# Kernel tuning notes

Hardware: AMD Instinct MI355X
Metric: run time of the kernel (lower is better)

The kernel has to match this reference:

```python
"""Hybrid parallel-head-group decoder (HGRN2 | gated DeltaNet | Mamba-2 SSD | retention), one inference step over DEPTH layers.

Each layer: h = h + W_out[l] @ concat_g( gate_g * mixer_g(RMSNorm(h)) ), where all four head groups read columns of ONE
combined input projection W_in[l]. A final RMSNorm follows the last layer. 16 learned meta tokens are prepended to every
prompt sequence (positions 0..15) and dropped from y_prompt; sample sequences already hold them in their recurrent state.

Inputs:
  x_prompt       (BATCH, SEQ, D_MODEL)
  x_sample       (DEC_BATCH, DEC_SEQ, D_MODEL)      tokens at positions PAST_LEN .. PAST_LEN+DEC_SEQ-1
  state_hgrn     (DEPTH, DEC_BATCH, HG_HEADS, HEAD_DIM, HEAD_DIM)   HGRN2 state S (forget/key dim, value dim)
  state_gdn      (DEPTH, DEC_BATCH, GDN_HEADS, HEAD_DIM, HEAD_DIM)  gated-delta state S (key dim, value dim)
  state_gdn_conv (DEPTH, DEC_BATCH, CONV_W-1, GDN_CONV_DIM)         last CONV_W-1 pre-conv q/k/v rows
  state_ssd      (DEPTH, DEC_BATCH, SSD_HEADS, SSD_STATE, HEAD_DIM) SSD state h (state dim, head dim)
  state_ssd_conv (DEPTH, DEC_BATCH, CONV_W-1, SSD_CONV_DIM)         last CONV_W-1 pre-conv x/B/C rows
  state_ret      (DEPTH, DEC_BATCH, RET_HEADS, HEAD_DIM, HEAD_DIM)  retention state (key dim, value dim)
  followed by the weights (per-layer arrays stacked on a leading DEPTH axis).
Returns the tuple
  (y_prompt (BATCH, SEQ, D_MODEL), y_sample (DEC_BATCH, DEC_SEQ, D_MODEL),
   new_hgrn_p, new_gdn_p, new_gdn_conv_p, new_ssd_p, new_ssd_conv_p, new_ret_p,   shapes as the state inputs with BATCH
   new_hgrn_s, new_gdn_s, new_gdn_conv_s, new_ssd_s, new_ssd_conv_s, new_ret_s)   shapes as the state inputs (DEC_BATCH)
"""
import math
import jax, jax.numpy as jnp
from jax import lax
import numpy as np

D_MODEL = 1024
BATCH = 8
SEQ = 2048
DEPTH = 4
DEC_BATCH = 128
DEC_SEQ = 1
PAST_LEN = 16384

N_MIXERS = 4
MIX_W = D_MODEL
GROUP_W = MIX_W // N_MIXERS
HEAD_DIM = 64
HG_HEADS = GROUP_W // HEAD_DIM
GDN_HEADS = GROUP_W // HEAD_DIM
SSD_HEADS = GROUP_W // HEAD_DIM
RET_HEADS = GROUP_W // HEAD_DIM
SSD_GROUPS = 2
SSD_STATE = 128
CONV_W = 4
GDN_CONV_DIM = 3 * GROUP_W
SSD_CONV_DIM = GROUP_W + 2 * SSD_GROUPS * SSD_STATE
N_META = 16
CHUNK = 64
ROPE_BASE = 10000.0
EPS = 1e-6
TINY = 1e-30
DT_MIN = 1e-3
DT_MAX = 1e-1
QK_SCALE = HEAD_DIM ** -0.5
IN_SIZES = (GROUP_W, GROUP_W, GROUP_W, GROUP_W,
            GDN_CONV_DIM, GROUP_W, GDN_HEADS, GDN_HEADS,
            SSD_CONV_DIM, GROUP_W, SSD_HEADS,
            GROUP_W, GROUP_W, GROUP_W, GROUP_W)
IN_DIM = sum(IN_SIZES)
F32 = jnp.float32


def group_rms_norm(x, w, groups):
    b, t, width = x.shape
    xg = x.astype(F32).reshape(b, t, groups, width // groups)
    xg = xg * lax.rsqrt(jnp.mean(xg * xg, axis=-1, keepdims=True) + EPS)
    return xg.reshape(b, t, width) * w


def rms_norm(x, w):
    return group_rms_norm(x, w, 1)


def group_norm(x, w, bias, groups):
    b, t, width = x.shape
    xg = x.astype(F32).reshape(b, t, groups, width // groups)
    mu = jnp.mean(xg, axis=-1, keepdims=True)
    xc = xg - mu
    xg = xc * lax.rsqrt(jnp.mean(xc * xc, axis=-1, keepdims=True) + EPS)
    return xg.reshape(b, t, width) * w + bias


def l2_normalize(x):
    return x * lax.rsqrt(jnp.sum(x * x, axis=-1, keepdims=True) + EPS)


def to_heads(x, n):
    b, t, w = x.shape
    return x.reshape(b, t, n, w // n).transpose(0, 2, 1, 3)


def from_heads(o):
    b, h, t, d = o.shape
    return o.transpose(0, 2, 1, 3).reshape(b, t, h * d)


def to_chunks(a):
    b, h, t = a.shape[:3]
    return jnp.moveaxis(a.reshape(b, h, t // CHUNK, CHUNK, *a.shape[3:]), 2, 0)


def from_chunks(o):
    o = jnp.moveaxis(o, 0, 2)
    return o.reshape(o.shape[0], o.shape[1], -1, o.shape[-1])


def masked_exp(diff, mask):
    return jnp.where(mask, jnp.exp(jnp.where(mask, diff, 0.0)), 0.0)


def causal_conv(u, ctx, w, b=None):
    full = jnp.concatenate([ctx.astype(u.dtype), u], axis=1)
    y = lax.conv_general_dilated(full, w[:, None, :].astype(u.dtype), window_strides=(1,), padding='VALID',
                                 dimension_numbers=('NWC', 'WIO', 'NWC'), feature_group_count=u.shape[-1])
    if b is not None:
        y = y + b
    return y, full[:, full.shape[1] - (CONV_W - 1):]


def rotary(x, pos):
    half = x.shape[-1] // 2
    inv_freq = 1.0 / (ROPE_BASE ** jnp.linspace(0.0, 1.0, half, dtype=F32))
    ang = pos[:, None] * inv_freq[None, :]
    cos, sin = jnp.cos(ang), jnp.sin(ang)
    x1, x2 = x[..., :half], x[..., half:]
    return jnp.concatenate([x1 * cos - x2 * sin, x2 * cos + x1 * sin], axis=-1)


def chunk_scalar_decay(S, xs):
    q, k, v, g = xs
    c = g.shape[-1]
    G = jnp.cumsum(g, axis=-1)
    causal = jnp.tril(jnp.ones((c, c), bool))
    decay = masked_exp(G[..., :, None] - G[..., None, :], causal)
    scores = jnp.einsum('bhik,bhjk->bhij', q, k) * decay
    o = (jnp.einsum('bhij,bhjv->bhiv', scores, v)
         + jnp.einsum('bhik,bhkv->bhiv', q * jnp.exp(G)[..., None], S))
    g_last = G[..., -1:]
    S_new = (jnp.exp(g_last)[..., None] * S
             + jnp.einsum('bhjk,bhjv->bhkv', k * jnp.exp(g_last - G)[..., None], v))
    return S_new, o


def step_scalar_decay(S, xs):
    q, k, v, g = xs
    S = jnp.exp(g)[..., None, None] * S + k[..., :, None] * v[..., None, :]
    return S, jnp.einsum('bhk,bhkv->bhv', q, S)


def chunk_vector_decay(S, xs):
    q, k, v, g = xs
    c = g.shape[2]
    G = jnp.cumsum(g, axis=2)
    causal = jnp.tril(jnp.ones((c, c), bool))
    diff = G[:, :, :, None, :] - G[:, :, None, :, :]
    decay = masked_exp(diff, causal[:, :, None])
    scores = jnp.einsum('bhik,bhjk,bhijk->bhij', q, k, decay)
    o = (jnp.einsum('bhij,bhjv->bhiv', scores, v)
         + jnp.einsum('bhik,bhkv->bhiv', q * jnp.exp(G), S))
    g_last = G[:, :, -1]
    S_new = (jnp.exp(g_last)[..., None] * S
             + jnp.einsum('bhjk,bhjv->bhkv', k * jnp.exp(g_last[:, :, None] - G), v))
    return S_new, o


def step_vector_decay(S, xs):
    q, k, v, g = xs
    S = jnp.exp(g)[..., None] * S + k[..., :, None] * v[..., None, :]
    return S, jnp.einsum('bhk,bhkv->bhv', q, S)


def chunk_gated_delta(S, xs):
    q, k, v, g, beta = xs
    c = g.shape[-1]
    G = jnp.cumsum(g, axis=-1)
    causal = jnp.tril(jnp.ones((c, c), bool))
    strict = jnp.tril(jnp.ones((c, c), bool), -1)
    decay = masked_exp(G[..., :, None] - G[..., None, :], causal)
    m = jnp.where(strict, jnp.einsum('bhik,bhjk->bhij', k, k) * decay * beta[..., :, None], 0.0)
    lhs = jnp.eye(c, dtype=m.dtype) + m
    rhs = jnp.concatenate([v * beta[..., None], k * (beta * jnp.exp(G))[..., None]], axis=-1)
    sol = lax.linalg.triangular_solve(lhs, rhs, left_side=True, lower=True, unit_diagonal=True)
    dv = v.shape[-1]
    u = sol[..., :dv] - jnp.einsum('bhik,bhkv->bhiv', sol[..., dv:], S)
    qk = jnp.einsum('bhik,bhjk->bhij', q, k) * decay
    o = (jnp.einsum('bhik,bhkv->bhiv', q * jnp.exp(G)[..., None], S)
         + jnp.einsum('bhij,bhjv->bhiv', qk, u))
    g_last = G[..., -1:]
    S_new = (jnp.exp(g_last)[..., None] * S
             + jnp.einsum('bhjk,bhjv->bhkv', k * jnp.exp(g_last - G)[..., None], u))
    return S_new, o


def step_gated_delta(S, xs):
    q, k, v, g, beta = xs
    S = jnp.exp(g)[..., None, None] * S
    u = beta[..., None] * (v - jnp.einsum('bhk,bhkv->bhv', k, S))
    S = S + k[..., :, None] * u[..., None, :]
    return S, jnp.einsum('bhk,bhkv->bhv', q, S)


def run_mixer(chunk_fn, step_fn, args, S0, prompt):
    if prompt:
        S, o_meta = chunk_fn(S0, tuple(a[:, :, :N_META] for a in args))
        S, o = lax.scan(chunk_fn, S, tuple(to_chunks(a[:, :, N_META:]) for a in args))
        return S, jnp.concatenate([o_meta, from_chunks(o)], axis=2)
    S, o = lax.scan(step_fn, S0, tuple(jnp.moveaxis(a, 2, 0) for a in args))
    return S, jnp.moveaxis(o, 0, 2)


def mixer(hn, pos, w_in_l, lb, hgrn_norm_w_l, gdn_conv_w_l, gdn_a_log_l, gdn_dt_bias_l, gdn_norm_w_l,
          ssd_conv_w_l, ssd_conv_b_l, ssd_a_log_l, ssd_dt_bias_l, ssd_d_l, ssd_norm_w_l,
          ret_norm_w_l, ret_norm_b_l, w_out_l,
          s_hgrn, s_gdn, gdn_ctx, s_ssd, ssd_ctx, s_ret, prompt):
    bsz, t, _ = hn.shape
    proj = jnp.einsum('btd,de->bte', hn, w_in_l)
    offsets = [int(o) for o in np.cumsum(IN_SIZES)[:-1]]
    (a_q, a_f, a_i, a_z, b_qkv, b_z, b_a, b_b, c_xbc, c_z, c_dt,
     d_q, d_k, d_v, d_z) = jnp.split(proj, offsets, axis=-1)

    a_k = (1.0 - lb) * jax.nn.sigmoid(-a_f)
    log_f = jnp.log(jnp.maximum(lb + (1.0 - lb) * jax.nn.sigmoid(a_f), TINY))
    s_hgrn, o_a = run_mixer(chunk_vector_decay, step_vector_decay,
                            (to_heads(jax.nn.silu(a_q), HG_HEADS) * QK_SCALE, to_heads(a_k, HG_HEADS),
                             to_heads(a_i, HG_HEADS), to_heads(log_f, HG_HEADS)), s_hgrn, prompt)
    y_a = group_rms_norm(from_heads(o_a), hgrn_norm_w_l, HG_HEADS) * jax.nn.silu(a_z)

    b_conv, gdn_ctx = causal_conv(b_qkv, gdn_ctx, gdn_conv_w_l)
    b_q, b_k, b_v = jnp.split(jax.nn.silu(b_conv), 3, axis=-1)
    b_g = jnp.swapaxes(-jnp.exp(gdn_a_log_l) * jax.nn.softplus(b_a + gdn_dt_bias_l), 1, 2)
    b_beta = jnp.swapaxes(jax.nn.sigmoid(b_b), 1, 2)
    s_gdn, o_b = run_mixer(chunk_gated_delta, step_gated_delta,
                           (l2_normalize(to_heads(b_q, GDN_HEADS)) * QK_SCALE, l2_normalize(to_heads(b_k, GDN_HEADS)),
                            to_heads(b_v, GDN_HEADS), b_g, b_beta), s_gdn, prompt)
    y_b = group_rms_norm(from_heads(o_b), gdn_norm_w_l, GDN_HEADS) * jax.nn.silu(b_z)

    c_conv, ssd_ctx = causal_conv(c_xbc, ssd_ctx, ssd_conv_w_l, ssd_conv_b_l)
    c_x, c_b, c_c = jnp.split(jax.nn.silu(c_conv), [GROUP_W, GROUP_W + SSD_GROUPS * SSD_STATE], axis=-1)
    dt_h = jnp.swapaxes(jax.nn.softplus(c_dt + ssd_dt_bias_l), 1, 2)
    x_h = to_heads(c_x, SSD_HEADS)
    b_h = jnp.repeat(to_heads(c_b, SSD_GROUPS), SSD_HEADS // SSD_GROUPS, axis=1)
    c_h = jnp.repeat(to_heads(c_c, SSD_GROUPS), SSD_HEADS // SSD_GROUPS, axis=1)
    s_ssd, o_c = run_mixer(chunk_scalar_decay, step_scalar_decay,
                           (c_h, b_h, x_h * dt_h[..., None], dt_h * (-jnp.exp(ssd_a_log_l))[:, None]),
                           s_ssd, prompt)
    o_c = o_c + ssd_d_l[:, None, None] * x_h
    y_c = group_rms_norm(from_heads(o_c) * jax.nn.silu(c_z), ssd_norm_w_l, SSD_GROUPS)

    ret_log_decay = jnp.log1p(-jnp.exp2(-5.0 - jnp.arange(RET_HEADS, dtype=F32)))
    ret_g = jnp.broadcast_to(ret_log_decay[None, :, None], (bsz, RET_HEADS, t))
    s_ret, o_d = run_mixer(chunk_scalar_decay, step_scalar_decay,
                           (rotary(to_heads(d_q, RET_HEADS), pos), rotary(to_heads(d_k, RET_HEADS), pos) * QK_SCALE,
                            to_heads(d_v, RET_HEADS), ret_g), s_ret, prompt)
    y_d = group_norm(from_heads(o_d), ret_norm_w_l, ret_norm_b_l, RET_HEADS) * jax.nn.silu(d_z)

    y = jnp.concatenate([y_a, y_b, y_c, y_d], axis=-1)
    out = jnp.einsum('bte,ed->btd', y, w_out_l)
    return out, (s_hgrn, s_gdn, gdn_ctx, s_ssd, ssd_ctx, s_ret)


def zero_states(bsz):
    return (jnp.zeros((bsz, HG_HEADS, HEAD_DIM, HEAD_DIM), F32),
            jnp.zeros((bsz, GDN_HEADS, HEAD_DIM, HEAD_DIM), F32),
            jnp.zeros((bsz, CONV_W - 1, GDN_CONV_DIM), F32),
            jnp.zeros((bsz, SSD_HEADS, SSD_STATE, HEAD_DIM), F32),
            jnp.zeros((bsz, CONV_W - 1, SSD_CONV_DIM), F32),
            jnp.zeros((bsz, RET_HEADS, HEAD_DIM, HEAD_DIM), F32))


def stack_states(states, i, like):
    return jnp.stack([s[i] for s in states]).astype(like.dtype)


def setup_inputs(seed: int = 0) -> dict:
    key = jax.random.key(seed)
    ks = jax.random.split(key, 28)

    def nrm(k, shape, scale):
        return scale * jax.random.normal(k, shape, F32)

    def gain(k, shape):
        return 1.0 + 0.05 * jax.random.normal(k, shape, F32)

    def a_log(k, n):
        return jnp.log(jax.random.uniform(k, (DEPTH, n), F32, 1.0, 16.0))

    def dt_bias(k, n):
        dt = jnp.exp(jax.random.uniform(k, (DEPTH, n), F32, math.log(DT_MIN), math.log(DT_MAX)))
        return dt + jnp.log(-jnp.expm1(-dt))

    return {
        'x_prompt': nrm(ks[0], (BATCH, SEQ, D_MODEL), 1.0),
        'x_sample': nrm(ks[1], (DEC_BATCH, DEC_SEQ, D_MODEL), 1.0),
        'state_hgrn': nrm(ks[2], (DEPTH, DEC_BATCH, HG_HEADS, HEAD_DIM, HEAD_DIM), 0.5),
        'state_gdn': nrm(ks[3], (DEPTH, DEC_BATCH, GDN_HEADS, HEAD_DIM, HEAD_DIM), 0.5),
        'state_gdn_conv': nrm(ks[4], (DEPTH, DEC_BATCH, CONV_W - 1, GDN_CONV_DIM), 1.0),
        'state_ssd': nrm(ks[5], (DEPTH, DEC_BATCH, SSD_HEADS, SSD_STATE, HEAD_DIM), 0.5),
        'state_ssd_conv': nrm(ks[6], (DEPTH, DEC_BATCH, CONV_W - 1, SSD_CONV_DIM), 1.0),
        'state_ret': nrm(ks[7], (DEPTH, DEC_BATCH, RET_HEADS, HEAD_DIM, HEAD_DIM), 2.0),
        'meta_tokens': nrm(ks[8], (N_META, D_MODEL), 1.0),
        'norm_w': gain(ks[9], (DEPTH, D_MODEL)),
        'w_in': nrm(ks[10], (DEPTH, D_MODEL, IN_DIM), D_MODEL ** -0.5),
        'hgrn_lb_logits': nrm(ks[11], (DEPTH, GROUP_W), 0.5),
        'hgrn_norm_w': gain(ks[12], (DEPTH, GROUP_W)),
        'gdn_conv_w': nrm(ks[13], (DEPTH, CONV_W, GDN_CONV_DIM), CONV_W ** -0.5),
        'gdn_a_log': a_log(ks[14], GDN_HEADS),
        'gdn_dt_bias': dt_bias(ks[15], GDN_HEADS),
        'gdn_norm_w': gain(ks[16], (DEPTH, GROUP_W)),
        'ssd_conv_w': nrm(ks[17], (DEPTH, CONV_W, SSD_CONV_DIM), CONV_W ** -0.5),
        'ssd_conv_b': nrm(ks[18], (DEPTH, SSD_CONV_DIM), 0.02),
        'ssd_a_log': a_log(ks[19], SSD_HEADS),
        'ssd_dt_bias': dt_bias(ks[20], SSD_HEADS),
        'ssd_d': gain(ks[21], (DEPTH, SSD_HEADS)),
        'ssd_norm_w': gain(ks[22], (DEPTH, GROUP_W)),
        'ret_norm_w': gain(ks[23], (DEPTH, GROUP_W)),
        'ret_norm_b': nrm(ks[24], (DEPTH, GROUP_W), 0.02),
        'w_out': nrm(ks[25], (DEPTH, MIX_W, D_MODEL), MIX_W ** -0.5),
        'final_norm_w': gain(ks[26], (D_MODEL,)),
    }


def reference(x_prompt, x_sample, state_hgrn, state_gdn, state_gdn_conv, state_ssd, state_ssd_conv, state_ret,
              meta_tokens, norm_w, w_in, hgrn_lb_logits, hgrn_norm_w, gdn_conv_w, gdn_a_log, gdn_dt_bias, gdn_norm_w,
              ssd_conv_w, ssd_conv_b, ssd_a_log, ssd_dt_bias, ssd_d, ssd_norm_w, ret_norm_w, ret_norm_b,
              w_out, final_norm_w):
    bsz = x_prompt.shape[0]
    lb_w = jax.nn.softmax(hgrn_lb_logits.astype(F32), axis=0)
    lb_all = jnp.maximum(jnp.cumsum(lb_w, axis=0) - lb_w[0], 0.0)

    meta = jnp.broadcast_to(meta_tokens.astype(F32)[None], (bsz, N_META, D_MODEL))
    hp = jnp.concatenate([meta, x_prompt.astype(F32)], axis=1)
    hs = x_sample.astype(F32)
    pos_p = jnp.arange(hp.shape[1], dtype=F32)
    pos_s = PAST_LEN + jnp.arange(hs.shape[1], dtype=F32)

    st_p, st_s = [], []
    for l in range(DEPTH):
        lw = (w_in[l], lb_all[l], hgrn_norm_w[l], gdn_conv_w[l], gdn_a_log[l], gdn_dt_bias[l], gdn_norm_w[l],
              ssd_conv_w[l], ssd_conv_b[l], ssd_a_log[l], ssd_dt_bias[l], ssd_d[l], ssd_norm_w[l],
              ret_norm_w[l], ret_norm_b[l], w_out[l])
        dp, sp = mixer(rms_norm(hp, norm_w[l]), pos_p, *lw, *zero_states(bsz), True)
        hp = hp + dp
        past = tuple(a[l].astype(F32) for a in (state_hgrn, state_gdn, state_gdn_conv,
                                                 state_ssd, state_ssd_conv, state_ret))
        ds, ss = mixer(rms_norm(hs, norm_w[l]), pos_s, *lw, *past, False)
        hs = hs + ds
        st_p.append(sp)
        st_s.append(ss)

    y_prompt = rms_norm(hp[:, N_META:], final_norm_w).astype(x_prompt.dtype)
    y_sample = rms_norm(hs, final_norm_w).astype(x_sample.dtype)
    return (y_prompt, y_sample,
            stack_states(st_p, 0, state_hgrn), stack_states(st_p, 1, state_gdn),
            stack_states(st_p, 2, state_gdn_conv), stack_states(st_p, 3, state_ssd),
            stack_states(st_p, 4, state_ssd_conv), stack_states(st_p, 5, state_ret),
            stack_states(st_s, 0, state_hgrn), stack_states(st_s, 1, state_gdn),
            stack_states(st_s, 2, state_gdn_conv), stack_states(st_s, 3, state_ssd),
            stack_states(st_s, 4, state_ssd_conv), stack_states(st_s, 5, state_ret))
```

## Files before the change

### kernel.hip

```cpp
#include <hip/hip_runtime.h>
#include <hip/hip_cooperative_groups.h>
#include <cstdio>
#include <cstdint>

#define LAS __attribute__((address_space(3)))
typedef unsigned short bf16_t;
typedef short bf16x8 __attribute__((ext_vector_type(8)));
typedef float f32x4 __attribute__((ext_vector_type(4)));
typedef unsigned u32x4 __attribute__((ext_vector_type(4)));
typedef unsigned u32x2 __attribute__((ext_vector_type(2)));

constexpr int DM = 1024, NB = 8, SEQ = 2048, DEPTH = 4, DECB = 128, NMETA = 16, TP = SEQ + NMETA;
constexpr int MP = NB * TP;
constexpr int MROWS = MP + DECB;
constexpr int IN_DIM = 4108, NBIG = 4096, NSM = 12;
constexpr int PASTLEN = 16384;
constexpr float EPSF = 1e-6f;
constexpr int PC_AQ = 0, PC_AF = 256, PC_AI = 512, PC_AZ = 768, PC_BQKV = 1024, PC_BZ = 1792, PC_CXBC = 2048, PC_CZ = 2816, PC_DQ = 3072, PC_DK = 3328, PC_DV = 3584, PC_DZ = 3840;

constexpr size_t WS_BAR = 0;
constexpr size_t WS_WINT = 16384;
constexpr size_t WS_WOUTT = WS_WINT + (size_t)NBIG * DM * 2;
constexpr size_t WS_WSM = WS_WOUTT + (size_t)DM * DM * 2;
constexpr size_t WS_LB = WS_WSM + (size_t)DEPTH * NSM * DM * 4;
constexpr size_t WS_ROT = WS_LB + (size_t)DEPTH * 256 * 4;
constexpr size_t ROT_BYTES = ((size_t)(TP + 1) * 64 * 4 + 255) / 256 * 256;
constexpr size_t WS_H = WS_ROT + ROT_BYTES;
constexpr size_t WS_HB = WS_H + (size_t)MROWS * DM * 4;
constexpr size_t WS_RS = WS_HB + (size_t)MROWS * DM * 2;
constexpr size_t WS_PSM = WS_RS + (size_t)MROWS * 4;
constexpr size_t WS_PROJ = WS_PSM + (size_t)MROWS * NSM * 4;
constexpr size_t WS_Y = WS_PROJ + (size_t)MROWS * NBIG * 2;
constexpr size_t WS_E = WS_Y + (size_t)MROWS * DM * 2;
constexpr size_t WS_END = WS_E + (size_t)NB * 33 * 4 * 41728;

constexpr size_t O_YP = 0;
constexpr size_t O_YS = O_YP + (size_t)NB * SEQ * DM;
constexpr size_t O_HGRN_P = O_YS + (size_t)DECB * DM;
constexpr size_t O_GDN_P = O_HGRN_P + (size_t)DEPTH * NB * 4 * 64 * 64;
constexpr size_t O_GCONV_P = O_GDN_P + (size_t)DEPTH * NB * 4 * 64 * 64;
constexpr size_t O_SSD_P = O_GCONV_P + (size_t)DEPTH * NB * 3 * 768;
constexpr size_t O_SCONV_P = O_SSD_P + (size_t)DEPTH * NB * 4 * 128 * 64;
constexpr size_t O_RET_P = O_SCONV_P + (size_t)DEPTH * NB * 3 * 768;
constexpr size_t O_HGRN_S = O_RET_P + (size_t)DEPTH * NB * 4 * 64 * 64;
constexpr size_t O_GDN_S = O_HGRN_S + (size_t)DEPTH * DECB * 4 * 64 * 64;
constexpr size_t O_GCONV_S = O_GDN_S + (size_t)DEPTH * DECB * 4 * 64 * 64;
constexpr size_t O_SSD_S = O_GCONV_S + (size_t)DEPTH * DECB * 3 * 768;
constexpr size_t O_SCONV_S = O_SSD_S + (size_t)DEPTH * DECB * 4 * 128 * 64;
constexpr size_t O_RET_S = O_SCONV_S + (size_t)DEPTH * DECB * 3 * 768;
constexpr size_t O_END = O_RET_S + (size_t)DEPTH * DECB * 4 * 64 * 64;

struct Params {
    const float* x_prompt; const float* x_sample;
    const float* st_hgrn; const float* st_gdn; const float* st_gconv; const float* st_ssd; const float* st_sconv; const float* st_ret;
    const float* meta; const float* norm_w; const float* w_in; const float* lb_logits; const float* hgrn_norm_w;
    const float* gdn_conv_w; const float* gdn_a_log; const float* gdn_dt_bias; const float* gdn_norm_w;
    const float* ssd_conv_w; const float* ssd_conv_b; const float* ssd_a_log; const float* ssd_dt_bias; const float* ssd_d; const float* ssd_norm_w;
    const float* ret_norm_w; const float* ret_norm_b; const float* w_out; const float* final_norm_w;
    float* out; unsigned char* ws;
};

__device__ __forceinline__ float bf2f(bf16_t b) { return __uint_as_float(((unsigned)b) << 16); }
__device__ __forceinline__ bf16_t f2bf(float f) { unsigned u = __float_as_uint(f); u += 0x7FFFu + ((u >> 16) & 1u); return (bf16_t)(u >> 16); }
__device__ __forceinline__ unsigned pack_bf2(float lo, float hi) { return (unsigned)f2bf(lo) | ((unsigned)f2bf(hi) << 16); }
__device__ __forceinline__ float sigmoid_f(float x) { return 1.0f / (1.0f + __expf(-x)); }
__device__ __forceinline__ float silu_f(float x) { return x / (1.0f + __expf(-x)); }
__device__ __forceinline__ float softplus_f(float x) { return x > 20.0f ? x : log1pf(__expf(x)); }
__device__ __forceinline__ int opaque_tid() { int t = threadIdx.x; asm volatile("" : "+v"(t)); return t; }
__device__ __forceinline__ float lane_xor(float v, int k, int lane) { return __int_as_float(__builtin_amdgcn_ds_bpermute((lane ^ k) << 2, __float_as_int(v))); }
__device__ __forceinline__ float lane_up(float v, int k, int lane) { return __int_as_float(__builtin_amdgcn_ds_bpermute(((lane - k) & 63) << 2, __float_as_int(v))); }
__device__ __forceinline__ float wave_sum(float v, int lane) {
#pragma unroll
    for (int o = 32; o > 0; o >>= 1) v += lane_xor(v, o, lane);
    return v;
}


#define XB_TMO      128
#define XB_XCNT(j)  (256  + 64 * (j))
#define XB_XSUB(j)  (1280 + 64 * (j))
#define XB_XGEN(j)  (2304 + 64 * (j))
#define XB_TOP      3328
#define XB_TOPGEN   3392
#define XCD_BAR_WORDS 3456
#define XB_SPIN_CAP (1u << 22)
__device__ __forceinline__ unsigned xb_ld(unsigned* p)              { return __hip_atomic_load(p, __ATOMIC_RELAXED, __HIP_MEMORY_SCOPE_AGENT); }
__device__ __forceinline__ unsigned xb_add(unsigned* p, unsigned v) { return __hip_atomic_fetch_add(p, v, __ATOMIC_RELAXED, __HIP_MEMORY_SCOPE_AGENT); }
__device__ __forceinline__ unsigned xb_xcc_id() { return (unsigned)__builtin_amdgcn_s_getreg((3 << 11) | 20) & 0xFu; }
#define XB_SPIN(cond, bar) do { unsigned _sp = 0; while (cond) { __builtin_amdgcn_s_sleep(1); \
    if ((++_sp & 255u) == 0u) { if (xb_ld(&(bar)[XB_TMO])) break; if (_sp > XB_SPIN_CAP) { atomicAdd(&(bar)[XB_TMO], 1u); break; } } } } while (0)
struct XcdBarrier { unsigned* bar; unsigned x; volatile LAS unsigned* st; };
__device__ __forceinline__ XcdBarrier xcd_barrier_post(unsigned* bar, volatile LAS unsigned* st) {
    XcdBarrier b; b.bar = bar; b.x = xb_xcc_id(); b.st = st;
    if (threadIdx.x == 0) (void)xb_add(&bar[XB_XCNT(b.x)], 1u);
    return b;
}
__device__ __forceinline__ void xcd_barrier_complete(unsigned* bar, unsigned x, unsigned& nloc, unsigned& nx) {
    const unsigned G = gridDim.x * gridDim.y * gridDim.z;
    unsigned sum, cnt, mine, sp = 0u;
    for (;;) {
        sum = 0u; cnt = 0u; mine = 0u;
#pragma unroll
        for (unsigned j = 0; j < 16; ++j) { const unsigned c = xb_ld(&bar[XB_XCNT(j)]); sum += c; cnt += (c > 0u) ? 1u : 0u; mine = (j == x) ? c : mine; }
        if (sum == G) break;
        __builtin_amdgcn_s_sleep(1);
        if ((++sp & 255u) == 0u) { if (xb_ld(&bar[XB_TMO])) break; if (sp > XB_SPIN_CAP) { atomicAdd(&bar[XB_TMO], 1u); break; } }
    }
    nloc = mine > 0u ? mine : 1u; nx = cnt > 0u ? cnt : 1u;
}
__device__ __forceinline__ void xcd_barrier(const XcdBarrier& b0) {
    asm volatile("s_waitcnt vmcnt(0)" ::: "memory");
    __syncthreads();
    if (threadIdx.x == 0) {
        XcdBarrier b = b0; { unsigned x = xb_xcc_id(); asm volatile("" : "+s"(x)); b.x = x; }
        unsigned* bar = b.bar;
        __builtin_amdgcn_s_waitcnt(0);
        unsigned nloc = b.st[0], nx = b.st[1];
        if (nloc == 0u) { xcd_barrier_complete(bar, b.x, nloc, nx); b.st[0] = nloc; b.st[1] = nx; }
        const unsigned old = xb_add(&bar[XB_XSUB(b.x)], 1u);
        const unsigned gen = old / nloc;
        if (old + 1u == (gen + 1u) * nloc) {
            __builtin_amdgcn_fence(__ATOMIC_RELEASE, "agent");
            asm volatile("s_waitcnt vmcnt(0)" ::: "memory");
            const unsigned og = xb_add(&bar[XB_TOP], 1u);
            const unsigned tg = og / nx;
            if (og + 1u == (tg + 1u) * nx) xb_add(&bar[XB_TOPGEN], 1u);
            else XB_SPIN(xb_ld(&bar[XB_TOPGEN]) == tg, bar);
            __builtin_amdgcn_fence(__ATOMIC_ACQUIRE, "agent");
            xb_add(&bar[XB_XGEN(b.x)], 1u);
            asm volatile("s_waitcnt vmcnt(0)" ::: "memory");
        } else {
            XB_SPIN(xb_ld(&bar[XB_XGEN(b.x)]) == gen, bar);
            __builtin_amdgcn_fence(__ATOMIC_ACQUIRE, "agent");
            asm volatile("s_waitcnt vmcnt(0)" ::: "memory");
        }
    }
    __syncthreads();
}

namespace pg8 {
constexpr int BM = 256, BK = 64, HALF = 128, HTB = HALF * BK * 2, STAGE_BYTES = 8 * HTB, NXCD = 8, WGM = 8;
__host__ __device__ __forceinline__ int lds_byte(int r, int c) { const int st = (r >> 4) * 2 + (c >> 5), rr = r & 15, cc = c & 31, ob = rr * 64 + cc * 2; return st * 1024 + (ob ^ (((ob >> 9) & 1) << 5)); }
__host__ __device__ __forceinline__ void stage_rc(int b, int& R, int& C) { const int st = b / 1024, sb = b % 1024, swz = sb ^ (((sb >> 9) & 1) << 5); R = (st >> 1) * 16 + swz / 64; C = (st & 1) * 32 + (swz % 64) / 2; }
__host__ __device__ __forceinline__ int perm32(int rho) { const int n = rho >> 4, i = rho & 15; return 8 * (i >> 2) + 4 * n + (i & 3); }
struct Unit { int pm, pn; };
struct Gemm { const bf16_t* A; const bf16_t* Bt; int M, N, K; };
struct StaticOrder {
    int nM, nN, nwg, G, c;
    __host__ __device__ void init(int M, int N, int G_, int c_) { nM = M / BM; nN = N / BM; nwg = nM * nN; G = G_; c = c_; }
    __host__ __device__ bool next(int i, Unit& u) const {
        const long L = (long)i * G + c; if (L >= nwg) return false;
        int wgid = (int)L; { const int q = nwg / NXCD, r = nwg % NXCD, xcd = wgid % NXCD, off = wgid / NXCD; wgid = (xcd < r ? xcd * (q + 1) : r * (q + 1) + (xcd - r) * q) + off; }
        const int nig = WGM * nN, gid = wgid / nig, fm = gid * WGM, gsz = (nM - fm) < WGM ? (nM - fm) : WGM;
        u.pm = fm + ((wgid % nig) % gsz); u.pn = (wgid % nig) / gsz; return true;
    }
    __device__ __forceinline__ void a_ready(const Unit&) const {}
    __device__ __forceinline__ void done(const Unit&) const {}
};
typedef float f32x2_t __attribute__((ext_vector_type(2)));
typedef __bf16 bf16x2n_t __attribute__((ext_vector_type(2)));
__device__ __forceinline__ unsigned cvt_pk_bf16(float lo, float hi) { const f32x2_t f = {lo, hi}; return __builtin_bit_cast(unsigned, __builtin_convertvector(f, bf16x2n_t)); }

struct EpiProj {
    static constexpr bool PERM = true, AFTER_DRAIN = false;
    bf16_t* O; int ldc; const float* rs;
    __device__ __forceinline__ void operator()(const f32x4 (&acc)[2][2][4][2], const Unit& u, int wr, int wc, int fr, int fq) const {
        const int row0 = u.pm * BM + wr * 64 + fr; const int col0 = u.pn * BM + wc * 32 + 8 * fq;
#pragma unroll
        for (int ai = 0; ai < 2; ++ai)
#pragma unroll
            for (int m = 0; m < 4; ++m) { const int row = row0 + ai * HALF + m * 16; const float s = rs[row]; bf16_t* rowp = O + (size_t)row * ldc + col0;
#pragma unroll
                for (int bj = 0; bj < 2; ++bj) { const f32x4 v0 = acc[ai][bj][m][0] * s, v1 = acc[ai][bj][m][1] * s;
                    u32x4 w; w.x = cvt_pk_bf16(v0[0], v0[1]); w.y = cvt_pk_bf16(v0[2], v0[3]); w.z = cvt_pk_bf16(v1[0], v1[1]); w.w = cvt_pk_bf16(v1[2], v1[3]);
                    *(u32x4*)(rowp + bj * HALF) = w; } }
    }
};
struct EpiResid {
    static constexpr bool PERM = false, AFTER_DRAIN = false;
    float* C; int ldc;
    __device__ __forceinline__ void operator()(const f32x4 (&acc)[2][2][4][2], const Unit& u, int wr, int wc, int fr, int fq) const {
        const int row0 = u.pm * BM + wr * 64 + fr, col0 = u.pn * BM + wc * 32 + 4 * fq;
#pragma unroll
        for (int ai = 0; ai < 2; ++ai)
#pragma unroll
            for (int m = 0; m < 4; ++m) { float* rowp = C + (size_t)(row0 + ai * HALF + m * 16) * ldc + col0;
#pragma unroll
                for (int bj = 0; bj < 2; ++bj)
#pragma unroll
                    for (int n = 0; n < 2; ++n) { f32x4* p = (f32x4*)(rowp + bj * HALF + n * 16); *p = *p + acc[ai][bj][m][n]; } }
    }
};

template <class Epi, class Sched>
__device__ __forceinline__ void gemm_phase(LAS unsigned char* lds, const Gemm g, const Sched& S, const Epi& E) {
    const int tid = opaque_tid(), wid = __builtin_amdgcn_readfirstlane(tid >> 6), lane = tid & 63, wr = wid >> 2, wc = wid & 3, fr = lane & 15, fq = lane >> 4;
    const int K = g.K, nt = K / BK;
    unsigned voffA[2], voffB[2];
#pragma unroll
    for (int i = 0; i < 2; ++i) { int R, C; stage_rc(tid * 16 + i * 8192, R, C); const int Rb = Epi::PERM ? ((R & ~31) + perm32(R & 31)) : R;
        voffA[i] = (unsigned)(R * K + C) * 2u; voffB[i] = (unsigned)(Rb * K + C) * 2u; }
    const size_t kstep = (size_t)(BK * 2);
    const size_t hstep = (size_t)HALF * K * 2;
    const size_t tstep = 2 * hstep;
    const unsigned ldsw = (unsigned)wid * 1024u;
    const int aoff = lds_byte(wr * 64 + fr, fq * 8), boff = lds_byte(wc * 32 + fr, fq * 8);
#define PG8_SA(b, h) (((b) * 2 + (h)) * HTB)
#define PG8_SB(b, h) ((4 + (b) * 2 + (h)) * HTB)
#define PG8_STAGE(bufoff, gbase, voff) do { _Pragma("unroll") for (int _i = 0; _i < 2; ++_i) \
        __builtin_amdgcn_global_load_lds((const unsigned*)((const char*)(gbase) + (voff)[_i]), (LAS unsigned*)(lds + (bufoff) + ldsw + _i * 8192), 16, 0, 0); } while (0)
#define PG8_LDA(dst, b, h) do { _Pragma("unroll") for (int m = 0; m < 4; ++m) _Pragma("unroll") for (int k = 0; k < 2; ++k) dst[m][k] = *(const LAS bf16x8*)(lds + PG8_SA(b, h) + aoff + m * 2048 + k * 1024); } while (0)
#define PG8_LDB(dst, b, h) do { _Pragma("unroll") for (int n = 0; n < 2; ++n) _Pragma("unroll") for (int k = 0; k < 2; ++k) dst[n][k] = *(const LAS bf16x8*)(lds + PG8_SB(b, h) + boff + n * 2048 + k * 1024); } while (0)
#define PG8_MMA(ai, bj, At, Bt) do { __builtin_amdgcn_s_setprio(1); _Pragma("unroll") for (int m = 0; m < 4; ++m) _Pragma("unroll") for (int n = 0; n < 2; ++n) _Pragma("unroll") for (int k = 0; k < 2; ++k) \
        acc[ai][bj][m][n] = __builtin_amdgcn_mfma_f32_16x16x32_bf16(Bt[n][k], At[m][k], acc[ai][bj][m][n], 0, 0, 0); __builtin_amdgcn_s_setprio(0); } while (0)
#define PG8_WAIT_V(n) asm volatile("s_waitcnt vmcnt(" #n ")" ::: "memory")
#define PG8_WAIT_L(n) asm volatile("s_waitcnt lgkmcnt(" #n ")" ::: "memory")
#define PG8_BAR __builtin_amdgcn_s_barrier()
#define PG8_SCHED __builtin_amdgcn_sched_barrier(0)
    Unit cur, nxt; int ui = 0;
    if (!S.next(0, cur)) return;
    f32x4 acc[2][2][4][2];
#pragma unroll
    for (int a = 0; a < 2; ++a)
#pragma unroll
        for (int b = 0; b < 2; ++b)
#pragma unroll
            for (int m = 0; m < 4; ++m)
#pragma unroll
                for (int n = 0; n < 2; ++n) acc[a][b][m][n] = (f32x4){0.f, 0.f, 0.f, 0.f};
    bf16x8 At[4][2], B0[2][2], B1[2][2];
    const char* cA = (const char*)g.A + (size_t)cur.pm * tstep; const char* cB = (const char*)g.Bt + (size_t)cur.pn * tstep;
    S.a_ready(cur);
    PG8_STAGE(PG8_SB(0, 0), cB, voffB); PG8_STAGE(PG8_SA(0, 0), cA, voffA); PG8_STAGE(PG8_SB(0, 1), cB + hstep, voffB); PG8_STAGE(PG8_SA(0, 1), cA + hstep, voffA);
    if (wr == 1) PG8_BAR;
    PG8_WAIT_V(4); PG8_BAR;
    PG8_STAGE(PG8_SB(1, 0), cB + kstep, voffB); PG8_STAGE(PG8_SA(1, 0), cA + kstep, voffA); PG8_STAGE(PG8_SB(1, 1), cB + hstep + kstep, voffB);
    PG8_WAIT_V(6); PG8_BAR;
    for (;;) {
        const bool has_next = S.next(ui + 1, nxt);
        const char* nA = has_next ? (const char*)g.A + (size_t)nxt.pm * tstep : cA; const char* nB = has_next ? (const char*)g.Bt + (size_t)nxt.pn * tstep : cB;
        for (int t = 0; t < nt; t += 2) {
            const bool last = (t == nt - 2);
            const char* a1 = cA + (size_t)(t + 1) * kstep;
            const char* a2 = last ? nA : cA + (size_t)(t + 2) * kstep; const char* b2 = last ? nB : cB + (size_t)(t + 2) * kstep;
            const char* a3 = a2 + kstep; const char* b3 = b2 + kstep;
            if (last && has_next) S.a_ready(nxt);
            PG8_LDB(B0, 0, 0); PG8_SCHED; PG8_LDA(At, 0, 0); PG8_STAGE(PG8_SA(1, 1), a1 + hstep, voffA);
            PG8_WAIT_L(8); PG8_BAR; PG8_WAIT_L(0); PG8_MMA(0, 0, At, B0); PG8_BAR; PG8_SCHED;
            PG8_LDB(B1, 0, 1); PG8_STAGE(PG8_SB(0, 0), b2, voffB);
            PG8_BAR; PG8_WAIT_L(0); PG8_MMA(0, 1, At, B1); PG8_BAR;
            PG8_LDA(At, 0, 1); PG8_STAGE(PG8_SA(0, 0), a2, voffA);
            PG8_BAR; PG8_WAIT_L(0); PG8_MMA(1, 0, At, B0); PG8_BAR; PG8_SCHED;
            PG8_STAGE(PG8_SB(0, 1), b2 + hstep, voffB);
            PG8_WAIT_V(6); PG8_BAR; PG8_MMA(1, 1, At, B1); PG8_BAR;
            PG8_LDB(B0, 1, 0); PG8_SCHED; PG8_LDA(At, 1, 0); PG8_STAGE(PG8_SA(0, 1), a2 + hstep, voffA);
            PG8_WAIT_L(8); PG8_BAR; PG8_WAIT_L(0); PG8_MMA(0, 0, At, B0); PG8_BAR; PG8_SCHED;
            PG8_LDB(B1, 1, 1); PG8_STAGE(PG8_SB(1, 0), b3, voffB);
            PG8_BAR; PG8_WAIT_L(0); PG8_MMA(0, 1, At, B1); PG8_BAR;
            PG8_LDA(At, 1, 1); PG8_STAGE(PG8_SA(1, 0), a3, voffA);
            PG8_BAR; PG8_WAIT_L(0); PG8_MMA(1, 0, At, B0); PG8_BAR; PG8_SCHED;
            PG8_STAGE(PG8_SB(1, 1), b3 + hstep, voffB);
            PG8_WAIT_V(6); PG8_BAR; PG8_MMA(1, 1, At, B1); PG8_BAR;
        }
        if constexpr (!Epi::AFTER_DRAIN) { E(acc, cur, wr, wc, fr, fq); S.done(cur); }
        if (!has_next) break;
#pragma unroll
        for (int a = 0; a < 2; ++a)
#pragma unroll
            for (int b = 0; b < 2; ++b)
#pragma unroll
                for (int m = 0; m < 4; ++m)
#pragma unroll
                    for (int n = 0; n < 2; ++n) acc[a][b][m][n] = (f32x4){0.f, 0.f, 0.f, 0.f};
        cur = nxt; cA = nA; cB = nB; ++ui;
    }
    PG8_WAIT_V(0);
    if (wr == 0) PG8_BAR;
    PG8_BAR;
#undef PG8_SA
#undef PG8_SB
#undef PG8_STAGE
#undef PG8_LDA
#undef PG8_LDB
#undef PG8_MMA
#undef PG8_WAIT_V
#undef PG8_WAIT_L
#undef PG8_BAR
#undef PG8_SCHED
}
}

__device__ __forceinline__ int win_col(int n) { return n < 2048 ? n : (n < 3072 ? n + 8 : n + 12); }
__device__ __forceinline__ int win_smcol(int j) { return j < 8 ? 2048 + j : 3080 + (j - 8); }

__device__ __forceinline__ void convert_weights(const Params& p, int l_in, int l_out, LAS float* tile  , int tid, int blk, int nblk) {
    const int tiles_in = l_in >= 0 ? 64 * 16 : 0, tiles_out = l_out >= 0 ? 16 * 16 : 0;
    for (int t = blk; t < tiles_in + tiles_out; t += nblk) {
        const float* src; bf16_t* dst; int ld, n0, k0; const float* scale;
        if (t < tiles_in) { n0 = (t / 16) * 64; k0 = (t % 16) * 64; src = p.w_in + (size_t)l_in * DM * IN_DIM + win_col(n0); ld = IN_DIM; dst = (bf16_t*)(p.ws + WS_WINT); scale = p.norm_w + l_in * DM; }
        else { const int r = t - tiles_in; n0 = (r / 16) * 64; k0 = (r % 16) * 64; src = p.w_out + (size_t)l_out * DM * DM + n0; ld = DM; dst = (bf16_t*)(p.ws + WS_WOUTT); scale = nullptr; }
        __syncthreads();
#pragma unroll
        for (int n_ = 0; n_ < 8; ++n_) { const int e = tid + 512 * n_; const int kk = e >> 6, nn = e & 63; float v = src[(size_t)(k0 + kk) * ld + nn]; if (scale) v *= scale[k0 + kk]; tile[kk * 65 + nn] = v; }
        __syncthreads();
#pragma unroll
        for (int n_ = 0; n_ < 4; ++n_) { const int e = tid + 512 * n_; const int nn = e >> 5, kp = (e & 31) * 2; const unsigned w = pack_bf2(tile[kp * 65 + nn], tile[(kp + 1) * 65 + nn]);
            *(unsigned*)(dst + (size_t)(n0 + nn) * DM + k0 + kp) = w; }
    }
    __syncthreads();
}

__device__ void ph_prep(const Params& p_in, LAS unsigned char* lds_in, int blk, int nblk) {
    Params p = p_in; asm volatile("" : "+s"(p.ws), "+s"(p.out));
    LAS unsigned char* lds = lds_in; asm volatile("" : "+s"(lds));

    const int tid = opaque_tid();
    LAS float* tile = (LAS float*)lds;
    convert_weights(p, 0, 0, tile, tid, blk, nblk);
    for (int e = blk * 512 + tid; e < DEPTH * NSM * DM; e += nblk * 512) { const int l = e / (NSM * DM), r = e % (NSM * DM), j = r / DM, k = r % DM;
        ((float*)(p.ws + WS_WSM))[e] = p.w_in[(size_t)l * DM * IN_DIM + (size_t)k * IN_DIM + win_smcol(j)] * p.norm_w[l * DM + k]; }
    for (int c = blk * 512 + tid; c < 256; c += nblk * 512) { float lg[DEPTH], mx = -1e30f;
#pragma unroll
        for (int l = 0; l < DEPTH; ++l) { lg[l] = p.lb_logits[l * 256 + c]; mx = fmaxf(mx, lg[l]); }
        float s = 0.f;
#pragma unroll
        for (int l = 0; l < DEPTH; ++l) { lg[l] = expf(lg[l] - mx); s += lg[l]; }
        float cum = 0.f; const float w0 = lg[0] / s;
#pragma unroll
        for (int l = 0; l < DEPTH; ++l) { cum += lg[l] / s; ((float*)(p.ws + WS_LB))[l * 256 + c] = fmaxf(cum - w0, 0.f); } }
    for (int e = blk * 512 + tid; e < (TP + 1) * 32; e += nblk * 512) { const int pi = e >> 5, i = e & 31; const double pos = pi < TP ? (double)pi : (double)PASTLEN;
        const float invf = (float)(1.0 / pow(10000.0, (double)((float)i / 31.0f)));
        const double rev = pos * (double)invf * 0.15915494309189535; const float fr = (float)(rev - rint(rev));
        ((float*)(p.ws + WS_ROT))[e * 2 + 0] = __builtin_amdgcn_cosf(fr); ((float*)(p.ws + WS_ROT))[e * 2 + 1] = __builtin_amdgcn_sinf(fr); }
    float* h = (float*)(p.ws + WS_H);
    for (int e = blk * 512 + tid; e < MROWS * (DM / 4); e += nblk * 512) { const int row = e >> 8, c4 = (e & 255) * 4; const float* src;
        if (row < MP) { const int b = row / TP, t = row % TP; src = t < NMETA ? p.meta + t * DM : p.x_prompt + ((size_t)b * SEQ + (t - NMETA)) * DM; } else src = p.x_sample + (size_t)(row - MP) * DM;
        *(f32x4*)(h + (size_t)row * DM + c4) = *(const f32x4*)(src + c4); }
}

__device__ void ph_rownorm(const Params& p_in, int layer, int blk, int nblk) {
    Params p = p_in; asm volatile("" : "+s"(p.ws), "+s"(p.out));

    const int tid = opaque_tid(), wid = tid >> 6, lane = tid & 63;
    const float* h = (const float*)(p.ws + WS_H); bf16_t* hb = (bf16_t*)(p.ws + WS_HB); float* rs = (float*)(p.ws + WS_RS); float* psm = (float*)(p.ws + WS_PSM);
    const float* wsm = (const float*)(p.ws + WS_WSM) + (size_t)layer * NSM * DM;
    for (int row = blk * 8 + wid; row < MROWS; row += nblk * 8) {
        f32x4 v[4]; float ss = 0.f;
#pragma unroll
        for (int j = 0; j < 4; ++j) { v[j] = *(const f32x4*)(h + (size_t)row * DM + j * 256 + lane * 4); ss += v[j][0] * v[j][0] + v[j][1] * v[j][1] + v[j][2] * v[j][2] + v[j][3] * v[j][3]; }
        ss = wave_sum(ss, lane); const float r = rsqrtf(ss * (1.0f / DM) + EPSF);
#pragma unroll
        for (int j = 0; j < 4; ++j) { u32x2 w; w.x = pack_bf2(v[j][0], v[j][1]); w.y = pack_bf2(v[j][2], v[j][3]); *(u32x2*)(hb + (size_t)row * DM + j * 256 + lane * 4) = w; }
        float mine = 0.f;
        for (int q = 0; q < NSM; ++q) { float d = 0.f;
#pragma unroll
            for (int j = 0; j < 4; ++j) { const f32x4 w = *(const f32x4*)(wsm + q * DM + j * 256 + lane * 4); d += v[j][0] * w[0] + v[j][1] * w[1] + v[j][2] * w[2] + v[j][3] * w[3]; }
            d = wave_sum(d, lane); if (lane == q) mine = d * r; }
        if (lane < NSM) psm[(size_t)row * NSM + lane] = mine;
        if (lane == 0) rs[row] = r;
    }
}

__device__ void ph_gemm_in(const Params& p_in, int layer, LAS unsigned char* lds_in, int blk, int nblk) {
    Params p = p_in; asm volatile("" : "+s"(p.ws), "+s"(p.out));
    LAS unsigned char* lds = lds_in; asm volatile("" : "+s"(lds));

    pg8::Gemm g{(const bf16_t*)(p.ws + WS_HB), (const bf16_t*)(p.ws + WS_WINT), MROWS, NBIG, DM};
    pg8::StaticOrder S; S.init(MROWS, NBIG, nblk, blk);
    pg8::EpiProj E{(bf16_t*)(p.ws + WS_PROJ), NBIG, (const float*)(p.ws + WS_RS)};
    pg8::gemm_phase<pg8::EpiProj, pg8::StaticOrder>(lds, g, S, E);
}
__device__ void ph_gemm_out(const Params& p_in, int layer, LAS unsigned char* lds_in, int blk, int nblk) {
    Params p = p_in; asm volatile("" : "+s"(p.ws), "+s"(p.out));
    LAS unsigned char* lds = lds_in; asm volatile("" : "+s"(lds));

    pg8::Gemm g{(const bf16_t*)(p.ws + WS_Y), (const bf16_t*)(p.ws + WS_WOUTT), MROWS, DM, DM};
    pg8::StaticOrder S; S.init(MROWS, DM, nblk, blk);
    pg8::EpiResid E{(float*)(p.ws + WS_H), DM};
    pg8::gemm_phase<pg8::EpiResid, pg8::StaticOrder>(lds, g, S, E);
}

constexpr int TB = 16;
struct MixLds {
    static constexpr int QS = 0, KS = QS + TB * 128, VS = KS + TB * 128, DS = VS + TB * 128, ZS = DS + TB * 128, XS = ZS + TB * 128, OS = XS + TB * 128, BS = OS + TB * 128, SC = BS + TB * 2, END = SC + TB * 2;
};

struct SeqInfo { int row0, T, dec, b; };
__device__ __forceinline__ SeqInfo seq_info(int s) { SeqInfo q; if (s < NB) { q.row0 = s * TP; q.T = TP; q.dec = 0; q.b = s; } else { q.row0 = MP + (s - NB); q.T = 1; q.dec = 1; q.b = s - NB; } return q; }

__device__ __forceinline__ float preconv(const bf16_t* proj, const SeqInfo& q, int t, int col, const float* ctx  , int ch) {
    if (t >= 0) return bf2f(proj[(size_t)(q.row0 + t) * NBIG + col]);
    return ctx ? ctx[(3 + t) * 768 + ch] : 0.f;
}

template <int DK, int NV, bool DELTA, bool VECDEC>
__device__ __forceinline__ void recur_batch(float (&S)[DK / (64 / NV)], LAS float* L, int nb, int wid, int lane) {
    constexpr int KQ = 64 / NV, KR = DK / KQ, DVT = 8 * NV;
    const int kq = lane / NV, vv = lane % NV, vcol = wid * NV + vv, hh = vcol >> 6;
    for (int t = 0; t < nb; ++t) {
        float kk[KR], qq[KR];
#pragma unroll
        for (int i = 0; i < KR; ++i) { kk[i] = L[MixLds::KS + t * 128 + kq * KR + i]; qq[i] = L[MixLds::QS + t * 128 + kq * KR + i]; }
        const float v = L[MixLds::VS + t * 128 + vcol];
        if (DELTA) {
            const float dec = L[MixLds::DS + t * 128 + hh]; float pk = 0.f;
#pragma unroll
            for (int i = 0; i < KR; ++i) { S[i] *= dec; pk += kk[i] * S[i]; }
#pragma unroll
            for (int o = NV; o < 64; o <<= 1) pk += lane_xor(pk, o, lane);
            const float u = L[MixLds::BS + t] * (v - pk);
#pragma unroll
            for (int i = 0; i < KR; ++i) S[i] += kk[i] * u;
        } else if (VECDEC) {
#pragma unroll
            for (int i = 0; i < KR; ++i) S[i] = L[MixLds::DS + t * 128 + kq * KR + i] * S[i] + kk[i] * v;
        } else {
            const float dec = L[MixLds::DS + t * 128 + hh];
#pragma unroll
            for (int i = 0; i < KR; ++i) S[i] = dec * S[i] + kk[i] * v;
        }
        float po = 0.f;
#pragma unroll
        for (int i = 0; i < KR; ++i) po += qq[i] * S[i];
#pragma unroll
        for (int o = NV; o < 64; o <<= 1) po += lane_xor(po, o, lane);
        if (kq == 0) L[MixLds::OS + t * 128 + vcol] = po;
    }
    (void)DVT;
}

template <int MIX>
__device__ void mixer_item(const Params& p, int layer, int s, int hu  , LAS float* L) {
    constexpr int DK = MIX == 2 ? 128 : 64, NV = MIX == 2 ? 16 : 8, KQ = 64 / NV, KR = DK / KQ, DVT = 8 * NV;
    const int tid = opaque_tid(), wid = tid >> 6, lane = tid & 63;
    const SeqInfo q = seq_info(s);
    const bf16_t* proj = (const bf16_t*)(p.ws + WS_PROJ); const float* psm = (const float*)(p.ws + WS_PSM); bf16_t* y = (bf16_t*)(p.ws + WS_Y);
    const float* lb = (const float*)(p.ws + WS_LB) + layer * 256; const float* rot = (const float*)(p.ws + WS_ROT);
    const int kq = lane / NV, vv = lane % NV, vcol = wid * NV + vv, hh = vcol >> 6;
    const int head = MIX == 2 ? hu * 2 + hh : hu;
    const float* ctx = nullptr; const float* cw = nullptr;
    if (MIX == 1) { cw = p.gdn_conv_w + (size_t)layer * 4 * 768; if (q.dec) ctx = p.st_gconv + ((size_t)layer * DECB + q.b) * 3 * 768; }
    if (MIX == 2) { cw = p.ssd_conv_w + (size_t)layer * 4 * 768; if (q.dec) ctx = p.st_sconv + ((size_t)layer * DECB + q.b) * 3 * 768; }
    float S[KR];
    {
        const float* st = MIX == 0 ? p.st_hgrn : MIX == 1 ? p.st_gdn : MIX == 2 ? p.st_ssd : p.st_ret;
#pragma unroll
        for (int i = 0; i < KR; ++i) S[i] = q.dec ? st[(((size_t)layer * DECB + q.b) * 4 + head) * DK * 64 + (size_t)(kq * KR + i) * 64 + (vcol & 63)] : 0.f;
    }
    float hc0 = 0.f, hc1 = 0.f;
    if (MIX == 1) { hc0 = -__expf(p.gdn_a_log[layer * 4 + hu]); hc1 = p.gdn_dt_bias[layer * 4 + hu]; }
    if (MIX == 3) { hc0 = 1.0f - exp2f(-5.0f - (float)hu); }

    for (int t0 = 0; t0 < q.T; t0 += TB) {
        const int nb = min(TB, q.T - t0);
        __syncthreads();
        if (MIX == 0) {
            for (int e = tid; e < nb * 64; e += 512) { const int t = e >> 6, d = e & 63, c = hu * 64 + d; const bf16_t* pr = proj + (size_t)(q.row0 + t0 + t) * NBIG;
                const float aq = bf2f(pr[PC_AQ + c]), af = bf2f(pr[PC_AF + c]), ai = bf2f(pr[PC_AI + c]), az = bf2f(pr[PC_AZ + c]), l_ = lb[c];
                L[MixLds::QS + t * 128 + d] = silu_f(aq) * 0.125f; L[MixLds::KS + t * 128 + d] = (1.0f - l_) * sigmoid_f(-af); L[MixLds::DS + t * 128 + d] = l_ + (1.0f - l_) * sigmoid_f(af);
                L[MixLds::VS + t * 128 + d] = ai; L[MixLds::ZS + t * 128 + d] = az; }
        } else if (MIX == 1) {
            for (int e = tid; e < nb * 192; e += 512) { const int t = e / 192, r = e % 192, part = r >> 6, d = r & 63, ch = part * 256 + hu * 64 + d, col = PC_BQKV + ch; const int tt = t0 + t;
                float a = 0.f;
#pragma unroll
                for (int j = 0; j < 4; ++j) a += cw[j * 768 + ch] * preconv(proj, q, tt - 3 + j, col, ctx, ch);
                a = silu_f(a);
                L[(part == 0 ? MixLds::QS : part == 1 ? MixLds::KS : MixLds::VS) + t * 128 + d] = a; }
            for (int e = tid; e < nb * 64; e += 512) { const int t = e >> 6, d = e & 63; L[MixLds::ZS + t * 128 + d] = bf2f(proj[(size_t)(q.row0 + t0 + t) * NBIG + PC_BZ + hu * 64 + d]); }
            if (tid < nb) { const float* ps = psm + (size_t)(q.row0 + t0 + tid) * NSM; const float g = hc0 * softplus_f(ps[hu] + hc1);
                L[MixLds::DS + tid * 128 + 0] = __expf(g); L[MixLds::BS + tid] = sigmoid_f(ps[4 + hu]); }
            __syncthreads();
            if (tid < nb * 2) { const int t = tid >> 1, which = tid & 1; const LAS float* src = L + (which ? MixLds::KS : MixLds::QS) + t * 128; float ss = 0.f;
                for (int d = 0; d < 64; ++d) ss += src[d] * src[d];
                L[MixLds::SC + tid] = rsqrtf(ss + EPSF) * (which ? 1.0f : 0.125f); }
            __syncthreads();
            for (int e = tid; e < nb * 128; e += 512) { const int t = e >> 7, r = e & 127, which = r >> 6, d = r & 63; L[(which ? MixLds::KS : MixLds::QS) + t * 128 + d] *= L[MixLds::SC + t * 2 + which]; }
        } else if (MIX == 2) {
            if (tid < nb * 2) { const int t = tid >> 1, h2 = tid & 1, hd = hu * 2 + h2; const float dt = softplus_f(psm[(size_t)(q.row0 + t0 + t) * NSM + 8 + hd] + p.ssd_dt_bias[layer * 4 + hd]);
                L[MixLds::BS + tid] = dt; L[MixLds::DS + t * 128 + h2] = __expf(-dt * __expf(p.ssd_a_log[layer * 4 + hd])); }
            __syncthreads();
            for (int e = tid; e < nb * 384; e += 512) { const int t = e / 384, r = e % 384, part = r >> 7, j = r & 127, ch = part * 256 + hu * 128 + j, col = PC_CXBC + ch; const int tt = t0 + t;
                float a = p.ssd_conv_b[layer * 768 + ch];
#pragma unroll
                for (int jj = 0; jj < 4; ++jj) a += cw[jj * 768 + ch] * preconv(proj, q, tt - 3 + jj, col, ctx, ch);
                a = silu_f(a);
                if (part == 0) { L[MixLds::XS + t * 128 + j] = a; L[MixLds::VS + t * 128 + j] = a * L[MixLds::BS + t * 2 + (j >> 6)]; }
                else if (part == 1) L[MixLds::KS + t * 128 + j] = a; else L[MixLds::QS + t * 128 + j] = a; }
            for (int e = tid; e < nb * 128; e += 512) { const int t = e >> 7, j = e & 127; L[MixLds::ZS + t * 128 + j] = bf2f(proj[(size_t)(q.row0 + t0 + t) * NBIG + PC_CZ + hu * 128 + j]); }
        } else {
            for (int e = tid; e < nb * 32; e += 512) { const int t = e >> 5, i = e & 31; const bf16_t* pr = proj + (size_t)(q.row0 + t0 + t) * NBIG; const int pidx = q.dec ? TP : (t0 + t);
                const float cs = rot[(pidx * 32 + i) * 2], sn = rot[(pidx * 32 + i) * 2 + 1];
                const float q1 = bf2f(pr[PC_DQ + hu * 64 + i]), q2 = bf2f(pr[PC_DQ + hu * 64 + 32 + i]), k1 = bf2f(pr[PC_DK + hu * 64 + i]), k2 = bf2f(pr[PC_DK + hu * 64 + 32 + i]);
                L[MixLds::QS + t * 128 + i] = q1 * cs - q2 * sn; L[MixLds::QS + t * 128 + 32 + i] = q2 * cs + q1 * sn;
                L[MixLds::KS + t * 128 + i] = (k1 * cs - k2 * sn) * 0.125f; L[MixLds::KS + t * 128 + 32 + i] = (k2 * cs + k1 * sn) * 0.125f; }
            for (int e = tid; e < nb * 64; e += 512) { const int t = e >> 6, d = e & 63; const bf16_t* pr = proj + (size_t)(q.row0 + t0 + t) * NBIG;
                L[MixLds::VS + t * 128 + d] = bf2f(pr[PC_DV + hu * 64 + d]); L[MixLds::ZS + t * 128 + d] = bf2f(pr[PC_DZ + hu * 64 + d]); }
            if (tid < nb) L[MixLds::DS + tid * 128] = hc0;
        }
        __syncthreads();
        recur_batch<DK, NV, MIX == 1, MIX == 0>(S, L, nb, wid, lane);
        __syncthreads();
        for (int t = wid; t < nb; t += 8) {
            const size_t yrow = (size_t)(q.row0 + t0 + t) * DM;
            if (MIX == 0 || MIX == 1) { const float o = L[MixLds::OS + t * 128 + lane]; const float ms = wave_sum(o * o, lane) * (1.0f / 64.0f);
                const float w = (MIX == 0 ? p.hgrn_norm_w : p.gdn_norm_w)[layer * 256 + hu * 64 + lane];
                y[yrow + (MIX == 0 ? 0 : 256) + hu * 64 + lane] = f2bf(o * rsqrtf(ms + EPSF) * w * silu_f(L[MixLds::ZS + t * 128 + lane])); }
            else if (MIX == 2) { float u[2]; float ss = 0.f;
#pragma unroll
                for (int r = 0; r < 2; ++r) { const int j = lane + 64 * r; const float o = L[MixLds::OS + t * 128 + j] + p.ssd_d[layer * 4 + hu * 2 + r] * L[MixLds::XS + t * 128 + j]; u[r] = o * silu_f(L[MixLds::ZS + t * 128 + j]); ss += u[r] * u[r]; }
                const float sc = rsqrtf(wave_sum(ss, lane) * (1.0f / 128.0f) + EPSF);
#pragma unroll
                for (int r = 0; r < 2; ++r) { const int j = lane + 64 * r; y[yrow + 512 + hu * 128 + j] = f2bf(u[r] * sc * p.ssd_norm_w[layer * 256 + hu * 128 + j]); } }
            else { const float o = L[MixLds::OS + t * 128 + lane]; const float mu = wave_sum(o, lane) * (1.0f / 64.0f); const float dv = o - mu; const float var = wave_sum(dv * dv, lane) * (1.0f / 64.0f);
                const int c = hu * 64 + lane;
                y[yrow + 768 + c] = f2bf((dv * rsqrtf(var + EPSF) * p.ret_norm_w[layer * 256 + c] + p.ret_norm_b[layer * 256 + c]) * silu_f(L[MixLds::ZS + t * 128 + lane])); }
        }
    }
    {
        float* so = p.out + (q.dec ? (MIX == 0 ? O_HGRN_S : MIX == 1 ? O_GDN_S : MIX == 2 ? O_SSD_S : O_RET_S) : (MIX == 0 ? O_HGRN_P : MIX == 1 ? O_GDN_P : MIX == 2 ? O_SSD_P : O_RET_P));
        const int nbt = q.dec ? DECB : NB;
#pragma unroll
        for (int i = 0; i < KR; ++i) so[(((size_t)layer * nbt + q.b) * 4 + head) * DK * 64 + (size_t)(kq * KR + i) * 64 + (vcol & 63)] = S[i];
    }
    if (MIX == 1 || MIX == 2) {
        float* co = p.out + (q.dec ? (MIX == 1 ? O_GCONV_S : O_SCONV_S) : (MIX == 1 ? O_GCONV_P : O_SCONV_P)) + ((size_t)layer * (q.dec ? DECB : NB) + q.b) * 3 * 768;
        const int nch = MIX == 1 ? 192 : 384;
        for (int e = tid; e < 3 * nch; e += 512) { const int r = e / nch, c = e % nch; int ch;
            if (MIX == 1) ch = (c >> 6) * 256 + hu * 64 + (c & 63); else ch = (c >> 7) * 256 + hu * 128 + (c & 127);
            co[r * 768 + ch] = preconv(proj, q, q.T - 3 + r, (MIX == 1 ? PC_BQKV : PC_CXBC) + ch, ctx, ch); }
    }
    (void)DVT;
}

constexpr int NCHUNK = 33;
constexpr int LDP = 72;
constexpr int LDP2 = 136;
constexpr int OSP = 68;
typedef short bf16x4 __attribute__((ext_vector_type(4)));
__device__ __forceinline__ f32x4 mfma16(bf16x8 a, bf16x8 b, f32x4 c) { return __builtin_amdgcn_mfma_f32_16x16x32_bf16(a, b, c, 0, 0, 0); }
__device__ __forceinline__ float fexp2(float x) { return __builtin_amdgcn_exp2f(x); }
__device__ __forceinline__ bf16x8 frag_ld(const LAS bf16_t* t, int pitch, int row, int col) { return *(const LAS bf16x8*)(t + row * pitch + col); }
__device__ __forceinline__ bf16x8 frag_ld_perm(const LAS bf16_t* t, int pitch, int row, int k0, int q) {
    const bf16x4 lo = *(const LAS bf16x4*)(t + row * pitch + k0 + 4 * q), hi = *(const LAS bf16x4*)(t + row * pitch + k0 + 16 + 4 * q);
    return __builtin_shufflevector(lo, hi, 0, 1, 2, 3, 4, 5, 6, 7);
}
__device__ __forceinline__ bf16x8 pack_acc2(const f32x4& a, const f32x4& b) {
    u32x4 w; w.x = pg8::cvt_pk_bf16(a[0], a[1]); w.y = pg8::cvt_pk_bf16(a[2], a[3]); w.z = pg8::cvt_pk_bf16(b[0], b[1]); w.w = pg8::cvt_pk_bf16(b[2], b[3]);
    return __builtin_bit_cast(bf16x8, w);
}
__device__ __forceinline__ void st_bf4(LAS bf16_t* dst, const f32x4& v) { u32x2 w; w.x = pg8::cvt_pk_bf16(v[0], v[1]); w.y = pg8::cvt_pk_bf16(v[2], v[3]); *(LAS u32x2*)dst = w; }
__device__ __forceinline__ void unpack_bf8(const u32x4& w, float* a) { const unsigned x[4] = {w.x, w.y, w.z, w.w};
#pragma unroll
    for (int k = 0; k < 4; ++k) { a[2 * k] = __uint_as_float(x[k] << 16); a[2 * k + 1] = __uint_as_float(x[k] & 0xffff0000u); } }
__device__ __forceinline__ u32x4 pack_bf8(const float* a) { u32x4 w; w.x = pg8::cvt_pk_bf16(a[0], a[1]); w.y = pg8::cvt_pk_bf16(a[2], a[3]); w.z = pg8::cvt_pk_bf16(a[4], a[5]); w.w = pg8::cvt_pk_bf16(a[6], a[7]); return w; }

constexpr size_t HR_QF = 0, HR_OI = 8192, HR_DS = 16384, HR_VEC = 24576, HR_UNIT = 25088;
constexpr size_t SS_QF = 0, SS_HEAD = 16384  , SS_VEC = 65536  , SS_UNIT = 66560;
constexpr size_t GD_U = 0, GD_W = 8192, GD_Q = 16384, GD_P = 24576, GD_K = 32768, GD_VEC = 40960, GD_UNIT = 41728;
constexpr size_t YOFF_R = 37748736;
static_assert((size_t)NB * NCHUNK * 2 * SS_UNIT <= YOFF_R && YOFF_R + (size_t)NB * NCHUNK * 4 * HR_UNIT <= (size_t)NB * SEQ * DM * 4 && (size_t)NB * NCHUNK * 4 * HR_UNIT <= (size_t)MROWS * DM * 2 && (size_t)NB * NCHUNK * 4 * GD_UNIT == WS_END - WS_E, "scratch map");
__device__ __forceinline__ unsigned char* rec_hgrn(const Params& p, int b, int c, int h) { return p.ws + WS_HB + (size_t)((b * NCHUNK + c) * 4 + h) * HR_UNIT; }
__device__ __forceinline__ unsigned char* rec_ret(const Params& p, int b, int c, int h) { return (unsigned char*)(p.out + O_YP) + YOFF_R + (size_t)((b * NCHUNK + c) * 4 + h) * HR_UNIT; }
__device__ __forceinline__ unsigned char* rec_gdn(const Params& p, int b, int c, int h) { return p.ws + WS_E + (size_t)((b * NCHUNK + c) * 4 + h) * GD_UNIT; }
__device__ __forceinline__ unsigned char* rec_ssd(const Params& p, int b, int c, int g) { return (unsigned char*)(p.out + O_YP) + (size_t)((b * NCHUNK + c) * 2 + g) * SS_UNIT; }
__device__ __forceinline__ bf16x8 frag_scale(const bf16x8& f, const float (&sc)[8]) { const u32x4 w = __builtin_bit_cast(u32x4, f); float a[8]; unpack_bf8(w, a);
#pragma unroll
    for (int e = 0; e < 8; ++e) a[e] *= sc[e];
    return __builtin_bit_cast(bf16x8, pack_bf8(a)); }
__device__ __forceinline__ void st_acc_bf4(unsigned char* dst, const f32x4& v) { u32x2 w; w.x = pg8::cvt_pk_bf16(v[0], v[1]); w.y = pg8::cvt_pk_bf16(v[2], v[3]); *(u32x2*)dst = w; }
__device__ __forceinline__ f32x4 ld_acc_bf4(const unsigned char* src) { const u32x2 w = *(const u32x2*)src; return (f32x4){__uint_as_float(w.x << 16), __uint_as_float(w.x & 0xffff0000u), __uint_as_float(w.y << 16), __uint_as_float(w.y & 0xffff0000u)}; }

struct RetLds { static constexpr int QS = 0, KS = QS + 64 * LDP * 2, KT = KS + 64 * LDP * 2, VT = KT + 64 * LDP * 2, VH = VT + 64 * LDP * 2, PS = VH + 64 * LDP * 2, END = PS + 64 * LDP * 2; };
__device__ void ret_pre_unit(const Params& p, int layer, int b, int c, int hu, LAS unsigned char* lds) {
    const int tid = opaque_tid(), wid = tid >> 6, lane = tid & 63, fq = lane >> 4, fc = lane & 15;
    LAS bf16_t* Qs = (LAS bf16_t*)(lds + RetLds::QS); LAS bf16_t* Ks = (LAS bf16_t*)(lds + RetLds::KS); LAS bf16_t* KT = (LAS bf16_t*)(lds + RetLds::KT);
    LAS bf16_t* VT = (LAS bf16_t*)(lds + RetLds::VT); LAS bf16_t* VH = (LAS bf16_t*)(lds + RetLds::VH); LAS bf16_t* Ps = (LAS bf16_t*)(lds + RetLds::PS);
    const bf16_t* proj = (const bf16_t*)(p.ws + WS_PROJ); const float* rot = (const float*)(p.ws + WS_ROT);
    const float lg2 = log2f(1.0f - exp2f(-5.0f - (float)hu));
    const int i0 = c == 0 ? 48 : 0, t0 = 64 * c - 48, nlast = 64 - i0;
    unsigned char* rec = rec_ret(p, b, c, hu);
    __syncthreads();
#pragma unroll
    for (int n_ = 0; n_ < 4; ++n_) { const int e = tid + 512 * n_; const int i = e >> 5, d = e & 31; float qa, qb, ka, kb;
        { const int tc = max(t0 + i, 0); const bf16_t* pr = proj + (size_t)(b * TP + tc) * NBIG; const float cs = rot[(tc * 32 + d) * 2], sn = rot[(tc * 32 + d) * 2 + 1];
            const float q1 = bf2f(pr[PC_DQ + hu * 64 + d]), q2 = bf2f(pr[PC_DQ + hu * 64 + 32 + d]), k1 = bf2f(pr[PC_DK + hu * 64 + d]), k2 = bf2f(pr[PC_DK + hu * 64 + 32 + d]);
            const float mk = i >= i0 ? 1.0f : 0.0f;
            qa = (q1 * cs - q2 * sn) * mk; qb = (q2 * cs + q1 * sn) * mk; ka = (k1 * cs - k2 * sn) * (0.125f * mk); kb = (k2 * cs + k1 * sn) * (0.125f * mk); }
        Qs[i * LDP + d] = f2bf(qa); Qs[i * LDP + 32 + d] = f2bf(qb); Ks[i * LDP + d] = f2bf(ka); Ks[i * LDP + 32 + d] = f2bf(kb);
        KT[d * LDP + i] = f2bf(ka); KT[(d + 32) * LDP + i] = f2bf(kb); }
#pragma unroll
    for (int n_ = 0; n_ < 8; ++n_) { const int e = tid + 512 * n_; const int i = e >> 6, d = e & 63;
        float v = bf2f(proj[(size_t)(b * TP + max(t0 + i, 0)) * NBIG + PC_DV + hu * 64 + d]); v = i >= i0 ? v : 0.f; const float vh = v * fexp2((float)(63 - i) * lg2);
        VT[d * LDP + i] = f2bf(v); VH[d * LDP + i] = f2bf(vh); }
    __syncthreads();
#pragma unroll
    for (int tt = 0; tt < 2; ++tt) { const int t = wid * 2 + tt, I = t >> 2, J = t & 3; f32x4 acc = (f32x4){0.f, 0.f, 0.f, 0.f};
        if (J <= I) {
#pragma unroll
            for (int s = 0; s < 2; ++s) acc = mfma16(frag_ld(Ks, LDP, 16 * J + fc, 32 * s + 8 * fq), frag_ld(Qs, LDP, 16 * I + fc, 32 * s + 8 * fq), acc); }
        const int i = 16 * I + fc;
#pragma unroll
        for (int r = 0; r < 4; ++r) { const int j = 16 * J + 4 * fq + r; acc[r] = (j <= i && j >= i0) ? acc[r] * fexp2((float)(i - j) * lg2) : 0.f; }
        st_bf4(Ps + i * LDP + 16 * J + 4 * fq, acc); }
    __syncthreads();
    { const int w = wid & 3; bf16x8 bb[2];
#pragma unroll
        for (int s = 0; s < 2; ++s) bb[s] = frag_ld(wid < 4 ? VT : VH, LDP, 16 * w + fc, 32 * s + 8 * fq);
        const LAS bf16_t* At = wid < 4 ? Ps : KT; unsigned char* dst = rec + (wid < 4 ? HR_OI : HR_DS);
#pragma unroll
        for (int m = 0; m < 4; ++m) { f32x4 acc = (f32x4){0.f, 0.f, 0.f, 0.f};
#pragma unroll
            for (int s = 0; s < 2; ++s) acc = mfma16(frag_ld(At, LDP, 16 * m + fc, 32 * s + 8 * fq), bb[s], acc);
            st_acc_bf4(dst + ((size_t)(w * 4 + m) * 64 + lane) * 8, acc); }
        { const float eg = fexp2((float)max(16 * (wid >> 1) + fc - i0 + 1, 0) * lg2); const float sc[8] = {eg, eg, eg, eg, eg, eg, eg, eg};
            *(bf16x8*)(rec + HR_QF + ((size_t)wid * 64 + lane) * 16) = frag_scale(frag_ld_perm(Qs, LDP, 16 * (wid >> 1) + fc, 32 * (wid & 1), fq), sc); }
        if (tid < 64) { float* gv = (float*)(rec + HR_VEC); gv[64 + tid] = fexp2((float)nlast * lg2); } }
}

struct HgLds { static constexpr int LS = 0  , KR = LS + 16384  , QR = KR + 16384  , QT = QR + 16384, QH = QT + 64 * LDP * 2, KT = QH + 64 * LDP * 2  ,
    KHT = KT + 160 * LDP * 2, VT = KHT + 64 * LDP * 2, PS = VT + 64 * LDP * 2, AV = PS + 64 * LDP * 2, END = AV + 256; };
__device__ void hgrn_pre_unit(const Params& p, int layer, int b, int c, int hu, LAS unsigned char* lds) {
    const int tid = opaque_tid(), wid = tid >> 6, lane = tid & 63, fq = lane >> 4, fc = lane & 15;
    LAS float* Ls = (LAS float*)(lds + HgLds::LS); LAS float* Kr = (LAS float*)(lds + HgLds::KR); LAS float* Qr = (LAS float*)(lds + HgLds::QR);
    LAS bf16_t* Qt = (LAS bf16_t*)(lds + HgLds::QT); LAS bf16_t* Qh = (LAS bf16_t*)(lds + HgLds::QH); LAS bf16_t* Kt = (LAS bf16_t*)(lds + HgLds::KT); LAS bf16_t* KhT = (LAS bf16_t*)(lds + HgLds::KHT);
    LAS bf16_t* VT = (LAS bf16_t*)(lds + HgLds::VT); LAS bf16_t* Ps = (LAS bf16_t*)(lds + HgLds::PS); LAS float* Av = (LAS float*)(lds + HgLds::AV);
    const bf16_t* proj = (const bf16_t*)(p.ws + WS_PROJ);
    const float lbv = ((const float*)(p.ws + WS_LB))[layer * 256 + hu * 64 + lane];
    const int i0 = c == 0 ? 48 : 0, t0 = 64 * c - 48;
    unsigned char* rec = rec_hgrn(p, b, c, hu);
    __syncthreads();
    if (wid < 4) { float acc = 0.f; float afr[16];
#pragma unroll
        for (int ii = 0; ii < 16; ++ii) { const int i = 16 * wid + ii; afr[ii] = bf2f(proj[(size_t)(b * TP + max(t0 + i, 0)) * NBIG + PC_AF + hu * 64 + lane]); }
#pragma unroll
        for (int ii = 0; ii < 16; ++ii) { const int i = 16 * wid + ii; float kk;
            { float af = afr[ii]; af = fminf(fmaxf(af, -30.f), 30.f);
                const float e = __expf(-af), sg = __builtin_amdgcn_rcpf(1.0f + e); const float f = lbv + (1.0f - lbv) * sg; const bool ok = i >= i0; kk = ok ? (1.0f - lbv) * e * sg : 0.f; acc += ok ? __log2f(fmaxf(f, 1e-30f)) : 0.f; }
            Ls[i * 64 + lane] = acc; Kr[i * 64 + lane] = kk; } }
    else {
#pragma unroll
        for (int n_ = 0; n_ < 16; ++n_) { const int e = tid - 256 + 256 * n_; const int i = e >> 6, d = e & 63;
            const bf16_t* pr = proj + (size_t)(b * TP + max(t0 + i, 0)) * NBIG; float q = silu_f(bf2f(pr[PC_AQ + hu * 64 + d])) * 0.125f, v = bf2f(pr[PC_AI + hu * 64 + d]); if (i < i0) { q = 0.f; v = 0.f; }
            Qr[i * 64 + d] = q; VT[d * LDP + i] = f2bf(v); } }
    __syncthreads();
#pragma unroll 2
    for (int n_ = 0; n_ < 8; ++n_) { const int e = tid + 512 * n_; const int i = e >> 6, d = e & 63, I = i >> 4;
        const float T0 = Ls[15 * 64 + d], T1 = Ls[31 * 64 + d], T2 = Ls[47 * 64 + d], T3 = Ls[63 * 64 + d];
        const float Bi = I == 0 ? 0.f : I == 1 ? T0 : I == 2 ? T0 + T1 : T0 + T1 + T2; const float Li = Ls[i * 64 + d], Gi = Bi + Li, Gl = T0 + T1 + T2 + T3;
        const float q = Qr[i * 64 + d], k = Kr[i * 64 + d];
        Qt[i * LDP + d] = f2bf(q * fexp2(Li)); Qh[i * LDP + d] = f2bf(q * fexp2(Gi)); KhT[d * LDP + i] = f2bf(k * fexp2(Gl - Gi));
        float Bp = Bi;
        Kt[((I == 0 ? 0 : I == 1 ? 16 : I == 2 ? 48 : 96) + i) * LDP + d] = f2bf(k * fexp2(Bp - Gi));
        if (I <= 0) { Bp = T0; Kt[(16 + i) * LDP + d] = f2bf(k * fexp2(Bp - Gi)); }
        if (I <= 1) { Bp = T0 + T1; Kt[(48 + i) * LDP + d] = f2bf(k * fexp2(Bp - Gi)); }
        if (I <= 2) { Bp = T0 + T1 + T2; Kt[(96 + i) * LDP + d] = f2bf(k * fexp2(Bp - Gi)); }
        if (i == 0) Av[d] = fexp2(Gl); }
    __syncthreads();
#pragma unroll
    for (int tt = 0; tt < 2; ++tt) { const int t = wid * 2 + tt, I = t >> 2, J = t & 3; f32x4 acc = (f32x4){0.f, 0.f, 0.f, 0.f};
        if (J <= I) { const int kb = (I == 0 ? 0 : I == 1 ? 16 : I == 2 ? 48 : 96) + 16 * J;
#pragma unroll
            for (int s = 0; s < 2; ++s) acc = mfma16(frag_ld(Kt, LDP, kb + fc, 32 * s + 8 * fq), frag_ld(Qt, LDP, 16 * I + fc, 32 * s + 8 * fq), acc); }
        const int i = 16 * I + fc;
#pragma unroll
        for (int r = 0; r < 4; ++r) { const int j = 16 * J + 4 * fq + r; acc[r] = (j <= i) ? acc[r] : 0.f; }
        st_bf4(Ps + i * LDP + 16 * J + 4 * fq, acc); }
    __syncthreads();
    { const int w = wid & 3; bf16x8 bb[2];
#pragma unroll
        for (int s = 0; s < 2; ++s) bb[s] = frag_ld(VT, LDP, 16 * w + fc, 32 * s + 8 * fq);
        const LAS bf16_t* At = wid < 4 ? Ps : KhT; unsigned char* dst = rec + (wid < 4 ? HR_OI : HR_DS);
#pragma unroll
        for (int m = 0; m < 4; ++m) { f32x4 acc = (f32x4){0.f, 0.f, 0.f, 0.f};
#pragma unroll
            for (int s = 0; s < 2; ++s) acc = mfma16(frag_ld(At, LDP, 16 * m + fc, 32 * s + 8 * fq), bb[s], acc);
            st_acc_bf4(dst + ((size_t)(w * 4 + m) * 64 + lane) * 8, acc); }
        *(bf16x8*)(rec + HR_QF + ((size_t)wid * 64 + lane) * 16) = frag_ld_perm(Qh, LDP, 16 * (wid >> 1) + fc, 32 * (wid & 1), fq);
        if (tid < 64) { float* gv = (float*)(rec + HR_VEC); gv[64 + tid] = Av[tid]; } }
}

struct SsdLds { static constexpr int CS = 0, BS = CS + 64 * LDP2 * 2, BT = BS + 64 * LDP2 * 2, XS = BT + 128 * LDP * 2, VT = XS + 64 * LDP2 * 2  , VH = VT + 2 * 64 * LDP * 2, PS = VH + 2 * 64 * LDP * 2  ,
    DT = PS + 67 * 384 * 2  , GV = DT + 512, END = GV + 512; };
constexpr int SSD_NPIECE = 67 * 48;
__device__ void ssd_pre_unit(const Params& p, int layer, int b, int c, int gg, LAS unsigned char* lds) {
    const int tid = opaque_tid(), wid = tid >> 6, lane = tid & 63, fq = lane >> 4, fc = lane & 15;
    LAS bf16_t* Cs = (LAS bf16_t*)(lds + SsdLds::CS); LAS bf16_t* Bs = (LAS bf16_t*)(lds + SsdLds::BS); LAS bf16_t* BT = (LAS bf16_t*)(lds + SsdLds::BT); LAS bf16_t* Xs = (LAS bf16_t*)(lds + SsdLds::XS);
    LAS bf16_t* VT = (LAS bf16_t*)(lds + SsdLds::VT); LAS bf16_t* VH = (LAS bf16_t*)(lds + SsdLds::VH); LAS bf16_t* Ps = (LAS bf16_t*)(lds + SsdLds::PS); LAS bf16_t* RawT = Ps;
    LAS float* DTv = (LAS float*)(lds + SsdLds::DT); LAS float* Gv = (LAS float*)(lds + SsdLds::GV);
    const bf16_t* projb = (const bf16_t*)(p.ws + WS_PROJ) + (size_t)(b * TP) * NBIG; const float* psmb = (const float*)(p.ws + WS_PSM) + (size_t)(b * TP) * NSM;
    const float* cw = p.ssd_conv_w + (size_t)layer * 4 * 768; const float* cb = p.ssd_conv_b + (size_t)layer * 768;
    constexpr float L2E = 1.4426950408889634f;
    const int hh = wid >> 2, ws = wid & 3;
    const int i0 = c == 0 ? 48 : 0, t0 = 64 * c - 48;
    unsigned char* rec = rec_ssd(p, b, c, gg);
    u32x4 raw[7];
#pragma unroll
    for (int k = 0; k < 7; ++k) { const int id = min(tid + 512 * k, SSD_NPIECE - 1), row = id / 48, seg = id % 48, t = t0 - 3 + row;
        const u32x4 v = *(const u32x4*)(projb + (size_t)max(t, 0) * NBIG + PC_CXBC + (seg >> 4) * 256 + gg * 128 + (seg & 15) * 8);
        raw[k] = t >= 0 ? v : (u32x4){0u, 0u, 0u, 0u}; }
    const float psmv = psmb[(size_t)max(t0 + lane, 0) * NSM + 8 + gg * 2 + (wid & 1)];
    __syncthreads();
    if (wid < 2) { const int hd = gg * 2 + wid;
        float dt = softplus_f(psmv + p.ssd_dt_bias[layer * 4 + hd]); dt = lane >= i0 ? dt : 0.f;
        float G = -dt * __expf(p.ssd_a_log[layer * 4 + hd]) * L2E;
#pragma unroll
        for (int o = 1; o < 64; o <<= 1) { const float t = lane_up(G, o, lane); if (lane >= o) G += t; }
        DTv[wid * 64 + lane] = dt; Gv[wid * 64 + lane] = G; }
#pragma unroll
    for (int k = 0; k < 7; ++k) { const int id = tid + 512 * k; if (id < SSD_NPIECE) *(LAS u32x4*)(RawT + (id / 48) * 384 + (id % 48) * 8) = raw[k]; }
    __syncthreads();
#pragma unroll 1
    for (int n = 0; n < 3; ++n) { const int e = tid + 512 * n, ch = e % 384, tr = e / 384, part = ch >> 7, j = ch & 127, chf = part * 256 + gg * 128 + j;
        const float w0 = cw[chf], w1 = cw[768 + chf], w2 = cw[2 * 768 + chf], w3 = cw[3 * 768 + chf], bias = cb[chf];
#pragma unroll
        for (int hf = 0; hf < 2; ++hf) { const int ib = 16 * tr + 8 * hf; float a[8], rw[11];
#pragma unroll
            for (int ii = 0; ii < 11; ++ii) rw[ii] = bf2f(RawT[(ib + ii) * 384 + ch]);
#pragma unroll
            for (int ii = 0; ii < 8; ++ii) { a[ii] = silu_f(bias + w0 * rw[ii] + w1 * rw[ii + 1] + w2 * rw[ii + 2] + w3 * rw[ii + 3]); if (ib + ii < i0) a[ii] = 0.f; }
            if (part == 0) { const int h2 = j >> 6, d = j & 63; const float gl = Gv[h2 * 64 + 63]; float xh[8];
#pragma unroll
                for (int ii = 0; ii < 8; ++ii) { const int i = ib + ii; Xs[i * LDP2 + j] = f2bf(a[ii]); a[ii] *= DTv[h2 * 64 + i]; xh[ii] = a[ii] * fexp2(gl - Gv[h2 * 64 + i]); }
                *(LAS u32x4*)(VT + (h2 * 64 + d) * LDP + ib) = pack_bf8(a); *(LAS u32x4*)(VH + (h2 * 64 + d) * LDP + ib) = pack_bf8(xh); }
            else if (part == 1) {
#pragma unroll
                for (int ii = 0; ii < 8; ++ii) Bs[(ib + ii) * LDP2 + j] = f2bf(a[ii]);
                *(LAS u32x4*)(BT + j * LDP + ib) = pack_bf8(a); }
            else {
#pragma unroll
                for (int ii = 0; ii < 8; ++ii) Cs[(ib + ii) * LDP2 + j] = f2bf(a[ii]); } } }
    __syncthreads();
#pragma unroll
    for (int tt = 0; tt < 2; ++tt) { const int t = wid * 2 + tt, I = t >> 2, J = t & 3; f32x4 acc = (f32x4){0.f, 0.f, 0.f, 0.f};
        if (J <= I) {
#pragma unroll
            for (int s = 0; s < 4; ++s) acc = mfma16(frag_ld(Bs, LDP2, 16 * J + fc, 32 * s + 8 * fq), frag_ld(Cs, LDP2, 16 * I + fc, 32 * s + 8 * fq), acc); }
        const int i = 16 * I + fc;
#pragma unroll
        for (int h2 = 0; h2 < 2; ++h2) { f32x4 pv; const float gi = Gv[h2 * 64 + i];
#pragma unroll
            for (int r = 0; r < 4; ++r) { const int j = 16 * J + 4 * fq + r; pv[r] = (j <= i && j >= i0) ? acc[r] * fexp2(gi - Gv[h2 * 64 + j]) : 0.f; }
            st_bf4(Ps + (h2 * 64 + i) * LDP + 16 * J + 4 * fq, pv); } }
    __syncthreads();
    { bf16x8 bv[2], bh[2]; unsigned char* hrec = rec + SS_HEAD + (size_t)hh * 24576; const float dsk = p.ssd_d[layer * 4 + gg * 2 + hh];
#pragma unroll
        for (int s = 0; s < 2; ++s) { bv[s] = frag_ld(VT, LDP, hh * 64 + 16 * ws + fc, 32 * s + 8 * fq); bh[s] = frag_ld(VH, LDP, hh * 64 + 16 * ws + fc, 32 * s + 8 * fq); }
#pragma unroll
        for (int mi = 0; mi < 4; ++mi) { f32x4 o1 = (f32x4){0.f, 0.f, 0.f, 0.f};
#pragma unroll
            for (int s = 0; s < 2; ++s) o1 = mfma16(frag_ld(Ps, LDP, hh * 64 + 16 * mi + fc, 32 * s + 8 * fq), bv[s], o1);
#pragma unroll
            for (int r = 0; r < 4; ++r) o1[r] += dsk * bf2f(Xs[(16 * mi + 4 * fq + r) * LDP2 + hh * 64 + 16 * ws + fc]);
            st_acc_bf4(hrec + ((size_t)(ws * 4 + mi) * 64 + lane) * 8, o1); }
#pragma unroll
        for (int m = 0; m < 8; ++m) { f32x4 d = (f32x4){0.f, 0.f, 0.f, 0.f};
#pragma unroll
            for (int s = 0; s < 2; ++s) d = mfma16(frag_ld(BT, LDP, 16 * m + fc, 32 * s + 8 * fq), bh[s], d);
            st_acc_bf4(hrec + 8192 + ((size_t)(ws * 8 + m) * 64 + lane) * 8, d); }
#pragma unroll
        for (int x = 0; x < 2; ++x) { const int sl = wid * 2 + x; *(bf16x8*)(rec + SS_QF + ((size_t)sl * 64 + lane) * 16) = frag_ld_perm(Cs, LDP2, 16 * (sl >> 2) + fc, 32 * (sl & 3), fq); }
        if (tid < 128) { float* gv = (float*)(rec + SS_VEC + (size_t)(tid >> 6) * 512); gv[tid & 63] = fexp2(Gv[tid]); if ((tid & 63) == 0) gv[64] = fexp2(Gv[(tid >> 6) * 64 + 63]); } }
}

struct GdLds { static constexpr int QF = 0, KF = 16384, VF = 32768, QN = 49152, KN = QN + 64 * LDP * 2, KNT = KN + 64 * LDP * 2, NM = KNT + 64 * LDP * 2, QK = NM + 64 * LDP * 2, WT = QK + 64 * LDP * 2,
    MD = WT + 64 * LDP * 2  , TD = MD + 4096  , GV = TD + 2048, BV = GV + 256, END = BV + 256; };
__device__ void gdn_pre_unit(const Params& p, int layer, int b, int c, int hu, LAS unsigned char* lds) {
    const int tid = opaque_tid(), wid = tid >> 6, lane = tid & 63, fq = lane >> 4, fc = lane & 15;
    LAS float* Qf = (LAS float*)(lds + GdLds::QF); LAS float* Kf = (LAS float*)(lds + GdLds::KF); LAS float* Vf = (LAS float*)(lds + GdLds::VF);
    LAS bf16_t* Qn = (LAS bf16_t*)(lds + GdLds::QN); LAS bf16_t* Kn = (LAS bf16_t*)(lds + GdLds::KN); LAS bf16_t* KnT = (LAS bf16_t*)(lds + GdLds::KNT);
    LAS bf16_t* NM = (LAS bf16_t*)(lds + GdLds::NM); LAS bf16_t* QK = (LAS bf16_t*)(lds + GdLds::QK); LAS bf16_t* Wt = (LAS bf16_t*)(lds + GdLds::WT);
    LAS float* MD = (LAS float*)(lds + GdLds::MD); LAS bf16_t* TD = (LAS bf16_t*)(lds + GdLds::TD); LAS float* Gv = (LAS float*)(lds + GdLds::GV); LAS float* Bv = (LAS float*)(lds + GdLds::BV);
    const bf16_t* proj = (const bf16_t*)(p.ws + WS_PROJ); const float* psm = (const float*)(p.ws + WS_PSM);
    const float* cw = p.gdn_conv_w + (size_t)layer * 4 * 768;
    unsigned char* gd = rec_gdn(p, b, c, hu);
    constexpr float L2E = 1.4426950408889634f;
    const int i0 = c == 0 ? 48 : 0, t0 = 64 * c - 48;
    __syncthreads();
    if (wid == 0) { const float* ps = psm + (size_t)(b * TP + max(t0 + lane, 0)) * NSM;
        float g = -__expf(p.gdn_a_log[layer * 4 + hu]) * softplus_f(ps[hu] + p.gdn_dt_bias[layer * 4 + hu]) * L2E, be = sigmoid_f(ps[4 + hu]); if (lane < i0) { g = 0.f; be = 0.f; }
#pragma unroll
        for (int o = 1; o < 64; o <<= 1) { const float t = lane_up(g, o, lane); if (lane >= o) g += t; }
        Gv[lane] = g; Bv[lane] = be; }
#pragma unroll
    for (int n_ = 0; n_ < 3; ++n_) { const int e = tid + 512 * n_; const int ch = e % 192, tr = e / 192, part = ch >> 6, d = ch & 63, chf = part * 256 + hu * 64 + d;
        const bf16_t* col = proj + (size_t)(b * TP) * NBIG + PC_BQKV + chf;
        const float w0 = cw[chf], w1 = cw[768 + chf], w2 = cw[2 * 768 + chf], w3 = cw[3 * 768 + chf];
        const int ts = t0 + 8 * tr;
        float raw[11];
#pragma unroll
        for (int ii = 0; ii < 11; ++ii) { const int t = ts - 3 + ii; const float v = bf2f(col[(size_t)max(t, 0) * NBIG]); raw[ii] = t >= 0 ? v : 0.f; }
        LAS float* dst = part == 0 ? Qf : part == 1 ? Kf : Vf;
#pragma unroll
        for (int ii = 0; ii < 8; ++ii) { const int i = 8 * tr + ii;
            float a = silu_f(w0 * raw[ii] + w1 * raw[ii + 1] + w2 * raw[ii + 2] + w3 * raw[ii + 3]); if (i < i0) a = 0.f;
            dst[i * 64 + d] = a; } }
    __syncthreads();
    { const int ri = tid >> 3, sg = tid & 7; float q[8], k[8], sq = 0.f, sk = 0.f;
#pragma unroll
        for (int x = 0; x < 8; ++x) { q[x] = Qf[ri * 64 + sg * 8 + x]; k[x] = Kf[ri * 64 + sg * 8 + x]; sq += q[x] * q[x]; sk += k[x] * k[x]; }
        sq += lane_xor(sq, 1, lane); sq += lane_xor(sq, 2, lane); sq += lane_xor(sq, 4, lane); sk += lane_xor(sk, 1, lane); sk += lane_xor(sk, 2, lane); sk += lane_xor(sk, 4, lane);
        const float rq = rsqrtf(sq + EPSF) * 0.125f, rk = rsqrtf(sk + EPSF);
#pragma unroll
        for (int x = 0; x < 8; ++x) { q[x] *= rq; k[x] *= rk; Kf[ri * 64 + sg * 8 + x] = k[x]; KnT[(sg * 8 + x) * LDP + ri] = f2bf(k[x]); }
        *(LAS u32x4*)(Qn + ri * LDP + sg * 8) = pack_bf8(q); *(LAS u32x4*)(Kn + ri * LDP + sg * 8) = pack_bf8(k); }
    __syncthreads();
#pragma unroll
    for (int tt = 0; tt < 2; ++tt) { const int t = wid * 2 + tt, I = t >> 2, J = t & 3; f32x4 a1 = (f32x4){0.f, 0.f, 0.f, 0.f}, a2 = (f32x4){0.f, 0.f, 0.f, 0.f};
        if (J <= I) {
#pragma unroll
            for (int s = 0; s < 2; ++s) { const bf16x8 kj = frag_ld(Kn, LDP, 16 * J + fc, 32 * s + 8 * fq); a1 = mfma16(kj, frag_ld(Kn, LDP, 16 * I + fc, 32 * s + 8 * fq), a1); a2 = mfma16(kj, frag_ld(Qn, LDP, 16 * I + fc, 32 * s + 8 * fq), a2); } }
        const int i = 16 * I + fc; const float gi = Gv[i], bi = Bv[i]; f32x4 nm, qk;
#pragma unroll
        for (int r = 0; r < 4; ++r) { const int j = 16 * J + 4 * fq + r; const float dec = j <= i ? fexp2(gi - Gv[j]) : 0.f; const float mm = j < i ? a1[r] * dec * bi : 0.f; nm[r] = -mm; qk[r] = a2[r] * dec;
            if (J == I) MD[(I * 16 + fc) * 16 + 4 * fq + r] = mm; }
        st_bf4(NM + i * LDP + 16 * J + 4 * fq, nm); st_bf4(QK + i * LDP + 16 * J + 4 * fq, qk); }
    __syncthreads();
    if (wid == 0) { const int I = fq, cc = fc; float x[16];
#pragma unroll
        for (int i = 0; i < 16; ++i) { float acc = (i == cc) ? 1.0f : 0.0f;
#pragma unroll
            for (int j = 0; j < i; ++j) acc -= MD[(I * 16 + i) * 16 + j] * x[j];
            x[i] = acc; TD[(I * 16 + i) * 16 + cc] = f2bf(acc); } }
    __syncthreads();
    const int isW = wid >> 2, ws = wid & 3, colx = 16 * ws + fc;
    const LAS float* rhs = isW ? Kf : Vf;
    f32x4 X[4];
    const f32x4 zero4 = (f32x4){0.f, 0.f, 0.f, 0.f};
#pragma unroll
    for (int I = 0; I < 4; ++I) { f32x4 acc;
#pragma unroll
        for (int r = 0; r < 4; ++r) { const int j = 16 * I + 4 * fq + r; const float sc = Bv[j] * (isW ? fexp2(Gv[j]) : 1.0f); acc[r] = sc * rhs[j * 64 + colx]; }
        if (I >= 1) acc = mfma16(frag_ld_perm(NM, LDP, 16 * I + fc, 0, fq), pack_acc2(X[0], I > 1 ? X[1] : zero4), acc);
        if (I == 3) acc = mfma16(frag_ld_perm(NM, LDP, 48 + fc, 32, fq), pack_acc2(X[2], zero4), acc);
        const bf16x4 tlo = *(const LAS bf16x4*)(TD + (I * 16 + fc) * 16 + 4 * fq); const bf16x4 z4 = (bf16x4){0, 0, 0, 0};
        X[I] = mfma16(__builtin_shufflevector(tlo, z4, 0, 1, 2, 3, 4, 5, 6, 7), pack_acc2(acc, zero4), zero4); }
    if (!isW) {
#pragma unroll
        for (int m = 0; m < 4; ++m) st_acc_bf4(gd + GD_U + ((size_t)(ws * 4 + m) * 64 + lane) * 8, X[m]); }
    else {
#pragma unroll
        for (int m = 0; m < 4; ++m)
#pragma unroll
            for (int r = 0; r < 4; ++r) Wt[(16 * m + 4 * fq + r) * LDP + colx] = f2bf(-X[m][r]); }
    __syncthreads();
    { const int tsel = wid >> 1; const LAS bf16_t* tile = tsel == 0 ? Wt : tsel == 1 ? Qn : tsel == 2 ? QK : KnT; unsigned char* dst = gd + (tsel == 0 ? GD_W : tsel == 1 ? GD_Q : tsel == 2 ? GD_P : GD_K);
#pragma unroll
        for (int x = 0; x < 4; ++x) { const int sl = (wid & 1) * 4 + x, m = sl >> 1, s = sl & 1; bf16x8 f = frag_ld_perm(tile, LDP, 16 * m + fc, 32 * s, fq);
            if (tsel == 1) { const float eg = fexp2(Gv[16 * m + fc]); const float sc[8] = {eg, eg, eg, eg, eg, eg, eg, eg}; f = frag_scale(f, sc); }
            if (tsel == 3) { float sc[8];
#pragma unroll
                for (int e = 0; e < 8; ++e) sc[e] = fexp2(Gv[63] - Gv[32 * s + 16 * (e >> 2) + 4 * fq + (e & 3)]);
                f = frag_scale(f, sc); }
            *(bf16x8*)(dst + ((size_t)sl * 64 + lane) * 16) = f; } }
    if (tid == 0) { float* gv = (float*)(gd + GD_VEC); gv[128] = fexp2(Gv[63]); }
}

template <int MIX> struct SeqRegs {
    static constexpr int DK = MIX == 2 ? 128 : 64, NT = DK / 16, NS = DK / 32;
    bf16x8 qf[MIX == 2 ? 2 : 4 * NS]; u32x2 oi[4]; u32x2 ds[NT]; f32x4 eg[MIX == 2 ? 4 : 1]; f32x4 al[MIX == 0 ? 4 : 1];
    __device__ __forceinline__ void load(const Params& p, int b, int c, int hp, int hsel, int hd, int ws, int lane, int fq, int wid = 0, int cq = -1) {
        const unsigned char* base = MIX == 2 ? rec_ssd(p, b, c, hp) : MIX == 0 ? rec_hgrn(p, b, c, hd) : rec_ret(p, b, c, hd);
        const unsigned char* q = (MIX == 2 && cq >= 0 ? rec_ssd(p, b, cq, hp) : base) + (MIX == 2 ? SS_QF : HR_QF); const unsigned char* o = MIX == 2 ? base + SS_HEAD + (size_t)hsel * 24576 : base + HR_OI;
        const unsigned char* d = MIX == 2 ? o + 8192 : base + HR_DS; const float* gv = (const float*)(MIX == 2 ? base + SS_VEC + (size_t)hsel * 512 : base + HR_VEC);
#pragma unroll
        for (int x = 0; x < (MIX == 2 ? 2 : 4 * NS); ++x) qf[x] = *(const bf16x8*)(q + ((size_t)(MIX == 2 ? 2 * wid + x : x) * 64 + lane) * 16);
#pragma unroll
        for (int mi = 0; mi < 4; ++mi) { oi[mi] = *(const u32x2*)(o + ((size_t)(ws * 4 + mi) * 64 + lane) * 8); if (MIX == 2) eg[mi] = *(const f32x4*)(gv + 16 * mi + 4 * fq); }
#pragma unroll
        for (int m = 0; m < NT; ++m) ds[m] = *(const u32x2*)(d + ((size_t)(ws * NT + m) * 64 + lane) * 8);
#pragma unroll
        for (int m = 0; m < (MIX == 0 ? 4 : 1); ++m) al[m] = MIX == 0 ? *(const f32x4*)(gv + 64 + 16 * m + 4 * fq) : (f32x4){gv[64], 0.f, 0.f, 0.f};
    }
};
__device__ __forceinline__ f32x4 unpack_acc(const u32x2& w) { return (f32x4){__uint_as_float(w.x << 16), __uint_as_float(w.x & 0xffff0000u), __uint_as_float(w.y << 16), __uint_as_float(w.y & 0xffff0000u)}; }
struct GdRegs { bf16x8 w[8], pq[8], qq[8], kk[8]; u32x2 u0[4]; float al;
    __device__ __forceinline__ void load_a(const unsigned char* gd, int ws, int lane) {
#pragma unroll
        for (int x = 0; x < 8; ++x) w[x] = *(const bf16x8*)(gd + GD_W + ((size_t)x * 64 + lane) * 16);
#pragma unroll
        for (int m = 0; m < 4; ++m) u0[m] = *(const u32x2*)(gd + GD_U + ((size_t)(ws * 4 + m) * 64 + lane) * 8); }
    __device__ __forceinline__ void load_b(const unsigned char* gd, int lane, int fq) {
        const float* gv = (const float*)(gd + GD_VEC);
#pragma unroll
        for (int x = 0; x < 8; ++x) { pq[x] = *(const bf16x8*)(gd + GD_P + ((size_t)x * 64 + lane) * 16); qq[x] = *(const bf16x8*)(gd + GD_Q + ((size_t)x * 64 + lane) * 16); }
        al = gv[128]; }
    __device__ __forceinline__ void load_k(const unsigned char* gd, int lane) {
#pragma unroll
        for (int x = 0; x < 8; ++x) kk[x] = *(const bf16x8*)(gd + GD_K + ((size_t)x * 64 + lane) * 16); }
};
template <int MIX>
__device__ void seq_item(const Params& p, int layer, int b_in, int hp_in, LAS unsigned char* lds) {
    constexpr int DK = MIX == 2 ? 128 : 64, NT = DK / 16, NS = DK / 32; constexpr bool SINGLE = MIX != 2;
    const int b = __builtin_amdgcn_readfirstlane(b_in), hp = __builtin_amdgcn_readfirstlane(hp_in);
    const int tid = opaque_tid(), wid = tid >> 6, lane = tid & 63, fq = lane >> 4, fc = lane & 15;
    const int hsel = SINGLE ? 0 : wid >> 2, hd = SINGLE ? hp : hp * 2 + hsel, ws = wid & 3; const bool cw = !SINGLE || wid < 4;
    LAS float* Os = (LAS float*)lds;
    const bf16_t* projb = (const bf16_t*)(p.ws + WS_PROJ) + (size_t)(b * TP) * NBIG; bf16_t* yb = (bf16_t*)(p.ws + WS_Y) + (size_t)(b * TP) * DM;
    f32x4 S[NT];
#pragma unroll
    for (int m = 0; m < NT; ++m) S[m] = (f32x4){0.f, 0.f, 0.f, 0.f};
    const f32x4 zero4 = (f32x4){0.f, 0.f, 0.f, 0.f};
    LAS float* NW = Os + 4 * 64 * OSP;
    if (tid < (SINGLE ? 64 : 128)) { const int cc = (SINGLE ? hp * 64 : hp * 128) + tid; NW[tid] = (MIX == 0 ? p.hgrn_norm_w : MIX == 1 ? p.gdn_norm_w : MIX == 2 ? p.ssd_norm_w : p.ret_norm_w)[layer * 256 + cc]; if (MIX == 3) NW[128 + tid] = p.ret_norm_b[layer * 256 + cc]; }
    SeqRegs<MIX == 1 ? 0 : MIX> R; GdRegs G;
    if (cw) { if (MIX == 1) { const unsigned char* g0 = rec_gdn(p, b, 0, hd); G.load_a(g0, ws, lane); G.load_b(g0, lane, fq); G.load_k(g0, lane); } else R.load(p, b, 0, hp, hsel, hd, ws, lane, fq, wid); }
    LAS unsigned char* QFs = (LAS unsigned char*)(NW + 256);
    if (MIX == 2) {
#pragma unroll
        for (int x = 0; x < 2; ++x) *(LAS bf16x8*)(QFs + ((size_t)(2 * wid + x) * 64 + lane) * 16) = R.qf[x];
        R.load(p, b, 0, hp, hsel, hd, ws, lane, fq, wid, 1); }
    __syncthreads();
    for (int c = 0; c < NCHUNK; ++c) {
        const int i0 = c == 0 ? 48 : 0, t0 = 64 * c - 48, cn = min(c + 1, NCHUNK - 1);
        LAS float* Ob = Os + ((c & 1) * 2 + hsel) * 64 * OSP;
        const int zri = tid >> 3, zsg = tid & 7;
        const bf16_t* zp = projb + (size_t)max(t0 + zri, 0) * NBIG + (MIX == 0 ? PC_AZ : MIX == 1 ? PC_BZ : MIX == 2 ? PC_CZ : PC_DZ) + (MIX == 2 ? hp * 128 + zsg * 16 : hd * 64 + zsg * 8);
        const u32x4 zr0 = *(const u32x4*)zp, zr1 = SINGLE ? zr0 : *(const u32x4*)(zp + 8);
        if (cw) {
        bf16x8 Sb[NS];
#pragma unroll
        for (int s = 0; s < NS; ++s) Sb[s] = pack_acc2(S[2 * s], S[2 * s + 1]);
        if (MIX == 1) {
            const unsigned char* gn = rec_gdn(p, b, cn, hd);
            bf16x8 ub[2]; f32x4 u[4];
#pragma unroll
            for (int m = 0; m < 4; ++m) { u[m] = unpack_acc(G.u0[m]);
#pragma unroll
                for (int s = 0; s < 2; ++s) u[m] = mfma16(G.w[m * 2 + s], Sb[s], u[m]); }
            G.load_a(gn, ws, lane);
#pragma unroll
            for (int s = 0; s < 2; ++s) ub[s] = pack_acc2(u[2 * s], u[2 * s + 1]);
#pragma unroll
            for (int mi = 0; mi < 4; ++mi) { f32x4 o1 = zero4, o2 = zero4;
#pragma unroll
                for (int s = 0; s < 2; ++s) { o1 = mfma16(G.pq[mi * 2 + s], ub[s], o1); o2 = mfma16(G.qq[mi * 2 + s], Sb[s], o2); }
#pragma unroll
                for (int r = 0; r < 4; ++r) Ob[(16 * mi + 4 * fq + r) * OSP + 16 * ws + fc] = o1[r] + o2[r]; }
            const float al = G.al; G.load_b(gn, lane, fq);
#pragma unroll
            for (int m = 0; m < 4; ++m) { S[m] = S[m] * al;
#pragma unroll
                for (int s = 0; s < 2; ++s) S[m] = mfma16(G.kk[m * 2 + s], ub[s], S[m]); }
            G.load_k(gn, lane);
        } else {
#pragma unroll
            for (int mi = 0; mi < 4; ++mi) { f32x4 o2 = zero4;
#pragma unroll
                for (int s = 0; s < NS; ++s) o2 = mfma16(MIX == 2 ? *(const LAS bf16x8*)(QFs + ((size_t)((c & 1) * 16 + mi * NS + s) * 64 + lane) * 16) : R.qf[MIX == 2 ? 0 : mi * NS + s], Sb[s], o2);
                const f32x4 o1 = unpack_acc(R.oi[mi]);
#pragma unroll
                for (int r = 0; r < 4; ++r) Ob[(16 * mi + 4 * fq + r) * OSP + 16 * ws + fc] = o1[r] + (MIX == 2 ? R.eg[MIX == 2 ? mi : 0][r] : 1.0f) * o2[r]; }
#pragma unroll
            for (int m = 0; m < NT; ++m) { const f32x4 d = unpack_acc(R.ds[m]);
#pragma unroll
                for (int r = 0; r < 4; ++r) S[m][r] = (MIX == 0 ? R.al[MIX == 0 ? (m & 3) : 0][r] : R.al[0][0]) * S[m][r] + d[r]; }
            if (MIX == 2) {
#pragma unroll
                for (int x = 0; x < 2; ++x) *(LAS bf16x8*)(QFs + ((size_t)(((c + 1) & 1) * 16 + 2 * wid + x) * 64 + lane) * 16) = R.qf[x]; }
            R.load(p, b, cn, hp, hsel, hd, ws, lane, fq, wid, MIX == 2 ? min(c + 2, NCHUNK - 1) : -1);
        }
        }
        if (MIX == 2) {
            const int ri = tid >> 3, sg = tid & 7;
            __syncthreads();
            float o[16], z[16]; unpack_bf8(zr0, z); unpack_bf8(zr1, z + 8); float q = 0.f; const LAS float* Oh = Os + ((c & 1) * 2 + (sg >> 2)) * 64 * OSP + ri * OSP + (sg & 3) * 16;
#pragma unroll
            for (int k4 = 0; k4 < 4; ++k4) { const f32x4 v = *(const LAS f32x4*)(Oh + 4 * k4); o[4 * k4] = v[0]; o[4 * k4 + 1] = v[1]; o[4 * k4 + 2] = v[2]; o[4 * k4 + 3] = v[3]; }
#pragma unroll
            for (int k = 0; k < 16; ++k) { o[k] *= silu_f(z[k]); q += o[k] * o[k]; }
            q += lane_xor(q, 1, lane); q += lane_xor(q, 2, lane); q += lane_xor(q, 4, lane);
            const float rstd = rsqrtf(q * (1.0f / 128.0f) + EPSF); const LAS float* nw = NW + sg * 16;
#pragma unroll
            for (int k = 0; k < 16; ++k) o[k] *= rstd * nw[k];
            if (ri >= i0) { u32x4* yp = (u32x4*)(yb + (size_t)(t0 + ri) * DM + 512 + hp * 128 + sg * 16); yp[0] = pack_bf8(o); yp[1] = pack_bf8(o + 8); }
        } else {
            const int ri = tid >> 3, sg = tid & 7;
            constexpr int YC = MIX == 0 ? 0 : MIX == 1 ? 256 : 768;
            __syncthreads();
            float o[8], z[8]; unpack_bf8(zr0, z);
            { const f32x4 va = *(const LAS f32x4*)(Ob + ri * OSP + sg * 8), vb = *(const LAS f32x4*)(Ob + ri * OSP + sg * 8 + 4); o[0] = va[0]; o[1] = va[1]; o[2] = va[2]; o[3] = va[3]; o[4] = vb[0]; o[5] = vb[1]; o[6] = vb[2]; o[7] = vb[3]; }
            const LAS float* nw = NW + sg * 8;
            if (MIX == 3) { float s = 0.f;
#pragma unroll
                for (int k = 0; k < 8; ++k) s += o[k];
                s += lane_xor(s, 1, lane); s += lane_xor(s, 2, lane); s += lane_xor(s, 4, lane); const float mu = s * (1.0f / 64.0f); float q = 0.f;
#pragma unroll
                for (int k = 0; k < 8; ++k) { o[k] -= mu; q += o[k] * o[k]; }
                q += lane_xor(q, 1, lane); q += lane_xor(q, 2, lane); q += lane_xor(q, 4, lane); const float rstd = rsqrtf(q * (1.0f / 64.0f) + EPSF); const LAS float* nb = NW + 128 + sg * 8;
#pragma unroll
                for (int k = 0; k < 8; ++k) o[k] = (o[k] * rstd * nw[k] + nb[k]) * silu_f(z[k]);
            } else { float q = 0.f;
#pragma unroll
                for (int k = 0; k < 8; ++k) q += o[k] * o[k];
                q += lane_xor(q, 1, lane); q += lane_xor(q, 2, lane); q += lane_xor(q, 4, lane); const float rstd = rsqrtf(q * (1.0f / 64.0f) + EPSF);
#pragma unroll
                for (int k = 0; k < 8; ++k) o[k] = o[k] * rstd * nw[k] * silu_f(z[k]); }
            if (ri >= i0) *(u32x4*)(yb + (size_t)(t0 + ri) * DM + YC + hd * 64 + sg * 8) = pack_bf8(o);
        }
    }
    if (cw) { float* so = p.out + (MIX == 0 ? O_HGRN_P : MIX == 1 ? O_GDN_P : MIX == 2 ? O_SSD_P : O_RET_P) + (((size_t)layer * NB + b) * 4 + hd) * (DK * 64);
#pragma unroll
        for (int m = 0; m < NT; ++m)
#pragma unroll
            for (int r = 0; r < 4; ++r) so[(16 * m + 4 * fq + r) * 64 + 16 * ws + fc] = S[m][r]; }
    if (MIX == 1 || MIX == 2) { float* co = p.out + (MIX == 1 ? O_GCONV_P : O_SCONV_P) + ((size_t)layer * NB + b) * 3 * 768;
        for (int e = tid; e < 3 * (SINGLE ? 192 : 384); e += 512) { const int r = e / (SINGLE ? 192 : 384), ch = e % (SINGLE ? 192 : 384), chf = SINGLE ? (ch >> 6) * 256 + hd * 64 + (ch & 63) : (ch >> 7) * 256 + hp * 128 + (ch & 127);
            co[r * 768 + chf] = bf2f(projb[(size_t)(TP - 3 + r) * NBIG + (MIX == 1 ? PC_BQKV : PC_CXBC) + chf]); } }
}

constexpr int N_MU = 14;
__device__ void ph_pre(const Params& p_in, int layer, LAS unsigned char* lds_in, int blk, int nblk) {
    Params p = p_in; asm volatile("" : "+s"(p.ws), "+s"(p.out));
    LAS unsigned char* lds = lds_in; asm volatile("" : "+s"(lds));
    convert_weights(p, layer + 1 < DEPTH ? layer + 1 : -1, layer, (LAS float*)lds, opaque_tid(), blk, nblk);
    for (int u = blk; u < NB * NCHUNK * 14; u += nblk) { const int t = u / 7, k = u % 7, v = t * 2 + (k & 1), b4 = v / (NCHUNK * 4), c4 = (v >> 2) % NCHUNK, h4 = v & 3;
#ifndef REP_U0
#define REP_U0 1
#define REP_U1 1
#define REP_U2 1
#define REP_U3 1
#endif
        for (int rep = 0; rep < (k < 2 ? REP_U0 : k < 4 ? REP_U1 : k < 6 ? REP_U2 : REP_U3); ++rep)
        if (k < 2) hgrn_pre_unit(p, layer, b4, c4, h4, lds);
        else if (k < 4) ret_pre_unit(p, layer, b4, c4, h4, lds);
        else if (k < 6) gdn_pre_unit(p, layer, b4, c4, h4, lds);
        else ssd_pre_unit(p, layer, t / (NCHUNK * 2), (t >> 1) % NCHUNK, t & 1, lds); }
}
__device__ void ph_seq(const Params& p_in, int layer, LAS unsigned char* lds_in, int blk, int nblk) {
    Params p = p_in; asm volatile("" : "+s"(p.ws), "+s"(p.out));
    LAS unsigned char* lds = lds_in; asm volatile("" : "+s"(lds));
    LAS float* L = (LAS float*)lds;
    if (blk < 112) { const int b = blk / 14, k = blk % 14;
        if (k < 2) seq_item<2>(p, layer, b, k, lds); else if (k < 6) seq_item<1>(p, layer, b, k - 2, lds); else if (k < 10) seq_item<0>(p, layer, b, k - 6, lds); else seq_item<3>(p, layer, b, k - 10, lds); }
    else for (int d = blk - 112; d < DECB * N_MU; d += nblk - 112) { const int s = NB + d / N_MU, mu = d % N_MU;
        if (mu < 4) mixer_item<0>(p, layer, s, mu, L); else if (mu < 8) mixer_item<1>(p, layer, s, mu - 4, L); else if (mu < 10) mixer_item<2>(p, layer, s, mu - 8, L); else mixer_item<3>(p, layer, s, mu - 10, L); }
}

__device__ void ph_final(const Params& p_in, int blk, int nblk) {
    Params p = p_in; asm volatile("" : "+s"(p.ws), "+s"(p.out));

    const int tid = opaque_tid(), wid = tid >> 6, lane = tid & 63;
    const float* h = (const float*)(p.ws + WS_H);
    for (int row = blk * 8 + wid; row < MROWS; row += nblk * 8) {
        float* dst;
        if (row < MP) { const int b = row / TP, t = row % TP; if (t < NMETA) continue; dst = p.out + O_YP + ((size_t)b * SEQ + (t - NMETA)) * DM; } else dst = p.out + O_YS + (size_t)(row - MP) * DM;
        f32x4 v[4]; float ss = 0.f;
#pragma unroll
        for (int j = 0; j < 4; ++j) { v[j] = *(const f32x4*)(h + (size_t)row * DM + j * 256 + lane * 4); ss += v[j][0] * v[j][0] + v[j][1] * v[j][1] + v[j][2] * v[j][2] + v[j][3] * v[j][3]; }
        const float r = rsqrtf(wave_sum(ss, lane) * (1.0f / DM) + EPSF);
#pragma unroll
        for (int j = 0; j < 4; ++j) { const f32x4 w = *(const f32x4*)(p.final_norm_w + j * 256 + lane * 4); *(f32x4*)(dst + j * 256 + lane * 4) = v[j] * r * w; }
    }
}

constexpr int LDS_STAGE = 160 * 1024 - 256;
constexpr int LDS_BYTES = LDS_STAGE + 16;
static_assert(MixLds::END * 4 <= LDS_STAGE && RetLds::END <= LDS_STAGE && SsdLds::END <= LDS_STAGE && 2 * 64 * LDP * 2 <= SsdLds::DT - SsdLds::PS && HgLds::END <= LDS_STAGE && GdLds::END <= LDS_STAGE && pg8::STAGE_BYTES <= LDS_STAGE && 4 * 64 * OSP * 4 + 1024 + 32768 <= LDS_STAGE, "LDS carve");

__global__ void __launch_bounds__(512, 2) k_mega(Params p) {
    extern __shared__ __attribute__((aligned(16))) unsigned char smem[];
    LAS unsigned char* lds = (LAS unsigned char*)smem;
    const int blk = blockIdx.x, nblk = gridDim.x;
    volatile LAS unsigned* xbw = (volatile LAS unsigned*)(lds + LDS_STAGE);
    if (threadIdx.x < 4) xbw[threadIdx.x] = 0u;
    __syncthreads();
    XcdBarrier xb = xcd_barrier_post((unsigned*)(p.ws + WS_BAR), xbw);
#ifndef REP_PREP
#define REP_PREP 1
#endif
#ifndef REP_ROWNORM
#define REP_ROWNORM 1
#endif
#ifndef REP_GEMMIN
#define REP_GEMMIN 1
#endif
#ifndef REP_GDNPRE
#define REP_GDNPRE 1
#endif
#ifndef REP_MIXER
#define REP_MIXER 1
#endif
    for (int r = 0; r < REP_PREP; ++r) { ph_prep(p, lds, blk, nblk); if (r + 1 < REP_PREP) xcd_barrier(xb); }
    cooperative_groups::this_grid().sync();
    xcd_barrier(xb);
#pragma unroll 1
    for (int l = 0; l < DEPTH; ++l) {
        for (int r = 0; r < REP_ROWNORM; ++r) { ph_rownorm(p, l, blk, nblk); xcd_barrier(xb); }
        for (int r = 0; r < REP_GEMMIN; ++r) { ph_gemm_in(p, l, lds, blk, nblk); xcd_barrier(xb); }
#ifndef REP_A
#define REP_A 1
#define REP_B 1
#endif
        for (int r = 0; r < REP_A; ++r) { ph_pre(p, l, lds, blk, nblk); xcd_barrier(xb); }
        for (int r = 0; r < REP_B; ++r) { ph_seq(p, l, lds, blk, nblk); xcd_barrier(xb); }
        ph_gemm_out(p, l, lds, blk, nblk);
        xcd_barrier(xb);
    }
    ph_final(p, blk, nblk);
}

extern "C" void kernel_launch(void* const* d_in, const int* in_sizes, int n_in, void* d_out, int out_size, void* d_ws, size_t ws_size, hipStream_t stream) {
    static int grid = 0;
    if (grid == 0) {
        if (n_in != 27 || (size_t)out_size != O_END || ws_size < WS_END) { fprintf(stderr, "kernel_launch: unexpected shapes: n_in %d out %d (want %zu) ws %zu (want %zu)\n", n_in, out_size, (size_t)O_END, ws_size, (size_t)WS_END); grid = -1; return; }
        if (hipFuncSetAttribute((const void*)k_mega, hipFuncAttributeMaxDynamicSharedMemorySize, LDS_BYTES) != hipSuccess) { fprintf(stderr, "kernel_launch: hipFuncSetAttribute failed\n"); grid = -1; return; }
        int dev = 0, cus = 0, per_cu = 0;
        if (hipGetDevice(&dev) != hipSuccess || hipDeviceGetAttribute(&cus, hipDeviceAttributeMultiprocessorCount, dev) != hipSuccess) { fprintf(stderr, "kernel_launch: device query failed\n"); grid = -1; return; }
        if (hipOccupancyMaxActiveBlocksPerMultiprocessor(&per_cu, (const void*)k_mega, 512, LDS_BYTES) != hipSuccess || per_cu < 1) { fprintf(stderr, "kernel_launch: occupancy query says %d blocks per CU\n", per_cu); grid = -1; return; }
        grid = cus;
    }
    if (grid < 0) return;
    Params p{};
    const float** pp = (const float**)&p;
    for (int i = 0; i < 27; ++i) pp[i] = (const float*)d_in[i];
    p.out = (float*)d_out; p.ws = (unsigned char*)d_ws;
    (void)hipMemsetAsync((unsigned char*)d_ws + WS_BAR, 0, 16384, stream);
    void* args[] = {&p};
    const hipError_t e = hipLaunchCooperativeKernel((const void*)k_mega, dim3(grid), dim3(512), args, LDS_BYTES, stream);
    if (e != hipSuccess) fprintf(stderr, "kernel_launch: cooperative launch failed: %s (grid %d)\n", hipGetErrorString(e), grid);
}
```

Measured before the change: 2.670 ms.

## Prefetch next chunk's projections in pre-units and split sequential output into post phase

The per-chunk precompute units for retention, HGRN2, gated DeltaNet and SSD now load the next unit's raw q/k/v (and rotary or gate scalars) into registers while the current unit runs, staging them through LDS with coalesced 16-byte loads instead of scattered global reads. The units are regrouped into per-mixer loops with staggered start offsets across blocks. The sequential scan phase is restructured to 128 items, and the output normalization and gating epilogue moves into a separate ph_post phase behind its own grid barrier. This aims to hide global-load latency and improve coalescing, at the cost of more registers and LDS and one extra barrier per layer.

```diff
diff --git a/kernel.hip b/kernel.hip
--- a/kernel.hip
+++ b/kernel.hip
@@ -570,27 +570,55 @@
 __device__ __forceinline__ void st_acc_bf4(unsigned char* dst, const f32x4& v) { u32x2 w; w.x = pg8::cvt_pk_bf16(v[0], v[1]); w.y = pg8::cvt_pk_bf16(v[2], v[3]); *(u32x2*)dst = w; }
 __device__ __forceinline__ f32x4 ld_acc_bf4(const unsigned char* src) { const u32x2 w = *(const u32x2*)src; return (f32x4){__uint_as_float(w.x << 16), __uint_as_float(w.x & 0xffff0000u), __uint_as_float(w.y << 16), __uint_as_float(w.y & 0xffff0000u)}; }
 
-struct RetLds { static constexpr int QS = 0, KS = QS + 64 * LDP * 2, KT = KS + 64 * LDP * 2, VT = KT + 64 * LDP * 2, VH = VT + 64 * LDP * 2, PS = VH + 64 * LDP * 2, END = PS + 64 * LDP * 2; };
-__device__ void ret_pre_unit(const Params& p, int layer, int b, int c, int hu, LAS unsigned char* lds) {
+template <int NR> struct Raw192 {
+    static constexpr int NP = NR * 24, PPT = (NP + 511) / 512;
+    u32x4 pc[PPT]; float sv[2];
+    __device__ __forceinline__ void load(const bf16_t* projb, int tfirst, int col0, int col1, int col2, int tid) {
+#pragma unroll
+        for (int k = 0; k < PPT; ++k) { const int id = min(tid + 512 * k, NP - 1), row = id / 24, seg = id % 24, part = seg >> 3, t = tfirst + row;
+            const u32x4 v = *(const u32x4*)(projb + (size_t)max(t, 0) * NBIG + (part == 0 ? col0 : part == 1 ? col1 : col2) + (seg & 7) * 8);
+            pc[k] = t >= 0 ? v : (u32x4){0u, 0u, 0u, 0u}; }
+    }
+    __device__ __forceinline__ void to_lds(LAS bf16_t* T  , int tid) const {
+#pragma unroll
+        for (int k = 0; k < PPT; ++k) { const int id = tid + 512 * k; if (id < NP) *(LAS u32x4*)(T + (id / 24) * 192 + (id % 24) * 8) = pc[k]; }
+    }
+};
+__device__ __forceinline__ void unit_bch(int v, int& b, int& c, int& h) { b = v / (NCHUNK * 4); c = (v >> 2) % NCHUNK; h = v & 3; }
+
+struct RetRaw { Raw192<64> q; u32x4 rt[2];
+    __device__ __forceinline__ void load(const Params& p, int v, int tid) { int b, c, h; unit_bch(v, b, c, h); const int t0 = 64 * c - 48;
+        q.load((const bf16_t*)(p.ws + WS_PROJ) + (size_t)(b * TP) * NBIG, t0, PC_DQ + h * 64, PC_DK + h * 64, PC_DV + h * 64, tid);
+#pragma unroll
+        for (int k = 0; k < 2; ++k) { const int id = tid + 512 * k, row = id >> 4, sg = id & 15; rt[k] = *(const u32x4*)((const float*)(p.ws + WS_ROT) + (size_t)max(t0 + row, 0) * 64 + sg * 4); } }
+};
+struct RetLds { static constexpr int QS = 0, KS = QS + 64 * LDP * 2, KT = KS + 64 * LDP * 2, VT = KT + 64 * LDP * 2, VH = VT + 64 * LDP * 2, PS = VH + 64 * LDP * 2, RAW = PS + 64 * LDP * 2, ROT = RAW + 64 * 192 * 2, END = ROT + 64 * 64 * 4; };
+__device__ void ret_pre_unit(const Params& p, int layer, int v_this, int v_next, RetRaw& RR, LAS unsigned char* lds) {
+    int b, c, hu; unit_bch(v_this, b, c, hu);
     const int tid = opaque_tid(), wid = tid >> 6, lane = tid & 63, fq = lane >> 4, fc = lane & 15;
     LAS bf16_t* Qs = (LAS bf16_t*)(lds + RetLds::QS); LAS bf16_t* Ks = (LAS bf16_t*)(lds + RetLds::KS); LAS bf16_t* KT = (LAS bf16_t*)(lds + RetLds::KT);
     LAS bf16_t* VT = (LAS bf16_t*)(lds + RetLds::VT); LAS bf16_t* VH = (LAS bf16_t*)(lds + RetLds::VH); LAS bf16_t* Ps = (LAS bf16_t*)(lds + RetLds::PS);
-    const bf16_t* proj = (const bf16_t*)(p.ws + WS_PROJ); const float* rot = (const float*)(p.ws + WS_ROT);
+    LAS bf16_t* RawT = (LAS bf16_t*)(lds + RetLds::RAW); LAS float* RotT = (LAS float*)(lds + RetLds::ROT);
     const float lg2 = log2f(1.0f - exp2f(-5.0f - (float)hu));
-    const int i0 = c == 0 ? 48 : 0, t0 = 64 * c - 48, nlast = 64 - i0;
+    const int i0 = c == 0 ? 48 : 0, nlast = 64 - i0;
     unsigned char* rec = rec_ret(p, b, c, hu);
     __syncthreads();
+    RR.q.to_lds(RawT, tid);
+#pragma unroll
+    for (int k = 0; k < 2; ++k) *(LAS u32x4*)(RotT + (tid + 512 * k) * 4) = RR.rt[k];
+    if (v_next >= 0) RR.load(p, v_next, tid);
+    __syncthreads();
 #pragma unroll
     for (int n_ = 0; n_ < 4; ++n_) { const int e = tid + 512 * n_; const int i = e >> 5, d = e & 31; float qa, qb, ka, kb;
-        { const int tc = max(t0 + i, 0); const bf16_t* pr = proj + (size_t)(b * TP + tc) * NBIG; const float cs = rot[(tc * 32 + d) * 2], sn = rot[(tc * 32 + d) * 2 + 1];
-            const float q1 = bf2f(pr[PC_DQ + hu * 64 + d]), q2 = bf2f(pr[PC_DQ + hu * 64 + 32 + d]), k1 = bf2f(pr[PC_DK + hu * 64 + d]), k2 = bf2f(pr[PC_DK + hu * 64 + 32 + d]);
+        { const LAS bf16_t* pr = RawT + i * 192; const float cs = RotT[i * 64 + 2 * d], sn = RotT[i * 64 + 2 * d + 1];
+            const float q1 = bf2f(pr[d]), q2 = bf2f(pr[32 + d]), k1 = bf2f(pr[64 + d]), k2 = bf2f(pr[96 + d]);
             const float mk = i >= i0 ? 1.0f : 0.0f;
             qa = (q1 * cs - q2 * sn) * mk; qb = (q2 * cs + q1 * sn) * mk; ka = (k1 * cs - k2 * sn) * (0.125f * mk); kb = (k2 * cs + k1 * sn) * (0.125f * mk); }
         Qs[i * LDP + d] = f2bf(qa); Qs[i * LDP + 32 + d] = f2bf(qb); Ks[i * LDP + d] = f2bf(ka); Ks[i * LDP + 32 + d] = f2bf(kb);
         KT[d * LDP + i] = f2bf(ka); KT[(d + 32) * LDP + i] = f2bf(kb); }
 #pragma unroll
     for (int n_ = 0; n_ < 8; ++n_) { const int e = tid + 512 * n_; const int i = e >> 6, d = e & 63;
-        float v = bf2f(proj[(size_t)(b * TP + max(t0 + i, 0)) * NBIG + PC_DV + hu * 64 + d]); v = i >= i0 ? v : 0.f; const float vh = v * fexp2((float)(63 - i) * lg2);
+        float v = bf2f(RawT[i * 192 + 128 + d]); v = i >= i0 ? v : 0.f; const float vh = v * fexp2((float)(63 - i) * lg2);
         VT[d * LDP + i] = f2bf(v); VH[d * LDP + i] = f2bf(vh); }
     __syncthreads();
 #pragma unroll
@@ -618,20 +646,28 @@
 }
 
 struct HgLds { static constexpr int LS = 0  , KR = LS + 16384  , QR = KR + 16384  , QT = QR + 16384, QH = QT + 64 * LDP * 2, KT = QH + 64 * LDP * 2  ,
-    KHT = KT + 160 * LDP * 2, VT = KHT + 64 * LDP * 2, PS = VT + 64 * LDP * 2, AV = PS + 64 * LDP * 2, END = AV + 256; };
-__device__ void hgrn_pre_unit(const Params& p, int layer, int b, int c, int hu, LAS unsigned char* lds) {
+    KHT = KT + 160 * LDP * 2, VT = KHT + 64 * LDP * 2, PS = VT + 64 * LDP * 2, AV = PS + 64 * LDP * 2, RAW = AV + 256, END = RAW + 64 * 192 * 2; };
+struct HgRaw { Raw192<64> q;
+    __device__ __forceinline__ void load(const Params& p, int v, int tid) { int b, c, h; unit_bch(v, b, c, h);
+        q.load((const bf16_t*)(p.ws + WS_PROJ) + (size_t)(b * TP) * NBIG, 64 * c - 48, PC_AQ + h * 64, PC_AF + h * 64, PC_AI + h * 64, tid); }
+};
+__device__ void hgrn_pre_unit(const Params& p, int layer, int v_this, int v_next, HgRaw& RR, LAS unsigned char* lds) {
+    int b, c, hu; unit_bch(v_this, b, c, hu);
     const int tid = opaque_tid(), wid = tid >> 6, lane = tid & 63, fq = lane >> 4, fc = lane & 15;
     LAS float* Ls = (LAS float*)(lds + HgLds::LS); LAS float* Kr = (LAS float*)(lds + HgLds::KR); LAS float* Qr = (LAS float*)(lds + HgLds::QR);
     LAS bf16_t* Qt = (LAS bf16_t*)(lds + HgLds::QT); LAS bf16_t* Qh = (LAS bf16_t*)(lds + HgLds::QH); LAS bf16_t* Kt = (LAS bf16_t*)(lds + HgLds::KT); LAS bf16_t* KhT = (LAS bf16_t*)(lds + HgLds::KHT);
     LAS bf16_t* VT = (LAS bf16_t*)(lds + HgLds::VT); LAS bf16_t* Ps = (LAS bf16_t*)(lds + HgLds::PS); LAS float* Av = (LAS float*)(lds + HgLds::AV);
-    const bf16_t* proj = (const bf16_t*)(p.ws + WS_PROJ);
+    LAS bf16_t* RawT = (LAS bf16_t*)(lds + HgLds::RAW);
     const float lbv = ((const float*)(p.ws + WS_LB))[layer * 256 + hu * 64 + lane];
-    const int i0 = c == 0 ? 48 : 0, t0 = 64 * c - 48;
+    const int i0 = c == 0 ? 48 : 0;
     unsigned char* rec = rec_hgrn(p, b, c, hu);
     __syncthreads();
+    RR.q.to_lds(RawT, tid);
+    if (v_next >= 0) RR.load(p, v_next, tid);
+    __syncthreads();
     if (wid < 4) { float acc = 0.f; float afr[16];
 #pragma unroll
-        for (int ii = 0; ii < 16; ++ii) { const int i = 16 * wid + ii; afr[ii] = bf2f(proj[(size_t)(b * TP + max(t0 + i, 0)) * NBIG + PC_AF + hu * 64 + lane]); }
+        for (int ii = 0; ii < 16; ++ii) { const int i = 16 * wid + ii; afr[ii] = bf2f(RawT[i * 192 + 64 + lane]); }
 #pragma unroll
         for (int ii = 0; ii < 16; ++ii) { const int i = 16 * wid + ii; float kk;
             { float af = afr[ii]; af = fminf(fmaxf(af, -30.f), 30.f);
@@ -640,7 +676,7 @@
     else {
 #pragma unroll
         for (int n_ = 0; n_ < 16; ++n_) { const int e = tid - 256 + 256 * n_; const int i = e >> 6, d = e & 63;
-            const bf16_t* pr = proj + (size_t)(b * TP + max(t0 + i, 0)) * NBIG; float q = silu_f(bf2f(pr[PC_AQ + hu * 64 + d])) * 0.125f, v = bf2f(pr[PC_AI + hu * 64 + d]); if (i < i0) { q = 0.f; v = 0.f; }
+            const LAS bf16_t* pr = RawT + i * 192; float q = silu_f(bf2f(pr[d])) * 0.125f, v = bf2f(pr[128 + d]); if (i < i0) { q = 0.f; v = 0.f; }
             Qr[i * 64 + d] = q; VT[d * LDP + i] = f2bf(v); } }
     __syncthreads();
 #pragma unroll 2
@@ -682,7 +718,17 @@
 struct SsdLds { static constexpr int CS = 0, BS = CS + 64 * LDP2 * 2, BT = BS + 64 * LDP2 * 2, XS = BT + 128 * LDP * 2, VT = XS + 64 * LDP2 * 2  , VH = VT + 2 * 64 * LDP * 2, PS = VH + 2 * 64 * LDP * 2  ,
     DT = PS + 67 * 384 * 2  , GV = DT + 512, END = GV + 512; };
 constexpr int SSD_NPIECE = 67 * 48;
-__device__ void ssd_pre_unit(const Params& p, int layer, int b, int c, int gg, LAS unsigned char* lds) {
+struct SsRaw { u32x4 raw[7]; float psmv;
+    __device__ __forceinline__ void load(const Params& p, int t, int tid) { const int b = t / (NCHUNK * 2), c = (t >> 1) % NCHUNK, gg = t & 1, t0 = 64 * c - 48;
+        const bf16_t* projb = (const bf16_t*)(p.ws + WS_PROJ) + (size_t)(b * TP) * NBIG;
+#pragma unroll
+        for (int k = 0; k < 7; ++k) { const int id = min(tid + 512 * k, SSD_NPIECE - 1), row = id / 48, seg = id % 48, tt = t0 - 3 + row;
+            const u32x4 v = *(const u32x4*)(projb + (size_t)max(tt, 0) * NBIG + PC_CXBC + (seg >> 4) * 256 + gg * 128 + (seg & 15) * 8);
+            raw[k] = tt >= 0 ? v : (u32x4){0u, 0u, 0u, 0u}; }
+        psmv = ((const float*)(p.ws + WS_PSM))[(size_t)(b * TP + max(t0 + (tid & 63), 0)) * NSM + 8 + gg * 2 + ((tid >> 6) & 1)]; }
+};
+__device__ void ssd_pre_unit(const Params& p, int layer, int t_this, int t_next, SsRaw& RR, LAS unsigned char* lds) {
+    const int b = t_this / (NCHUNK * 2), c = (t_this >> 1) % NCHUNK, gg = t_this & 1;
     const int tid = opaque_tid(), wid = tid >> 6, lane = tid & 63, fq = lane >> 4, fc = lane & 15;
     LAS bf16_t* Cs = (LAS bf16_t*)(lds + SsdLds::CS); LAS bf16_t* Bs = (LAS bf16_t*)(lds + SsdLds::BS); LAS bf16_t* BT = (LAS bf16_t*)(lds + SsdLds::BT); LAS bf16_t* Xs = (LAS bf16_t*)(lds + SsdLds::XS);
     LAS bf16_t* VT = (LAS bf16_t*)(lds + SsdLds::VT); LAS bf16_t* VH = (LAS bf16_t*)(lds + SsdLds::VH); LAS bf16_t* Ps = (LAS bf16_t*)(lds + SsdLds::PS); LAS bf16_t* RawT = Ps;
@@ -693,12 +739,7 @@
     const int hh = wid >> 2, ws = wid & 3;
     const int i0 = c == 0 ? 48 : 0, t0 = 64 * c - 48;
     unsigned char* rec = rec_ssd(p, b, c, gg);
-    u32x4 raw[7];
-#pragma unroll
-    for (int k = 0; k < 7; ++k) { const int id = min(tid + 512 * k, SSD_NPIECE - 1), row = id / 48, seg = id % 48, t = t0 - 3 + row;
-        const u32x4 v = *(const u32x4*)(projb + (size_t)max(t, 0) * NBIG + PC_CXBC + (seg >> 4) * 256 + gg * 128 + (seg & 15) * 8);
-        raw[k] = t >= 0 ? v : (u32x4){0u, 0u, 0u, 0u}; }
-    const float psmv = psmb[(size_t)max(t0 + lane, 0) * NSM + 8 + gg * 2 + (wid & 1)];
+    const float psmv = RR.psmv;
     __syncthreads();
     if (wid < 2) { const int hd = gg * 2 + wid;
         float dt = softplus_f(psmv + p.ssd_dt_bias[layer * 4 + hd]); dt = lane >= i0 ? dt : 0.f;
@@ -707,7 +748,8 @@
         for (int o = 1; o < 64; o <<= 1) { const float t = lane_up(G, o, lane); if (lane >= o) G += t; }
         DTv[wid * 64 + lane] = dt; Gv[wid * 64 + lane] = G; }
 #pragma unroll
-    for (int k = 0; k < 7; ++k) { const int id = tid + 512 * k; if (id < SSD_NPIECE) *(LAS u32x4*)(RawT + (id / 48) * 384 + (id % 48) * 8) = raw[k]; }
+    for (int k = 0; k < 7; ++k) { const int id = tid + 512 * k; if (id < SSD_NPIECE) *(LAS u32x4*)(RawT + (id / 48) * 384 + (id % 48) * 8) = RR.raw[k]; }
+    if (t_next >= 0) RR.load(p, t_next, tid);
     __syncthreads();
 #pragma unroll 1
     for (int n = 0; n < 3; ++n) { const int e = tid + 512 * n, ch = e % 384, tr = e / 384, part = ch >> 7, j = ch & 127, chf = part * 256 + gg * 128 + j;
@@ -763,32 +805,40 @@
 }
 
 struct GdLds { static constexpr int QF = 0, KF = 16384, VF = 32768, QN = 49152, KN = QN + 64 * LDP * 2, KNT = KN + 64 * LDP * 2, NM = KNT + 64 * LDP * 2, QK = NM + 64 * LDP * 2, WT = QK + 64 * LDP * 2,
-    MD = WT + 64 * LDP * 2  , TD = MD + 4096  , GV = TD + 2048, BV = GV + 256, END = BV + 256; };
-__device__ void gdn_pre_unit(const Params& p, int layer, int b, int c, int hu, LAS unsigned char* lds) {
+    MD = WT + 64 * LDP * 2  , TD = MD + 4096  , GV = TD + 2048, BV = GV + 256, RAW = BV + 256, END = RAW + 67 * 192 * 2; };
+struct GdRaw { Raw192<67> q;
+    __device__ __forceinline__ void load(const Params& p, int v, int tid) { int b, c, h; unit_bch(v, b, c, h); const int t0 = 64 * c - 48;
+        q.load((const bf16_t*)(p.ws + WS_PROJ) + (size_t)(b * TP) * NBIG, t0 - 3, PC_BQKV + h * 64, PC_BQKV + 256 + h * 64, PC_BQKV + 512 + h * 64, tid);
+        const float* ps = (const float*)(p.ws + WS_PSM) + (size_t)(b * TP + max(t0 + (tid & 63), 0)) * NSM; q.sv[0] = ps[h]; q.sv[1] = ps[4 + h]; }
+};
+__device__ void gdn_pre_unit(const Params& p, int layer, int v_this, int v_next, GdRaw& RR, LAS unsigned char* lds) {
+    int b, c, hu; unit_bch(v_this, b, c, hu);
     const int tid = opaque_tid(), wid = tid >> 6, lane = tid & 63, fq = lane >> 4, fc = lane & 15;
     LAS float* Qf = (LAS float*)(lds + GdLds::QF); LAS float* Kf = (LAS float*)(lds + GdLds::KF); LAS float* Vf = (LAS float*)(lds + GdLds::VF);
     LAS bf16_t* Qn = (LAS bf16_t*)(lds + GdLds::QN); LAS bf16_t* Kn = (LAS bf16_t*)(lds + GdLds::KN); LAS bf16_t* KnT = (LAS bf16_t*)(lds + GdLds::KNT);
     LAS bf16_t* NM = (LAS bf16_t*)(lds + GdLds::NM); LAS bf16_t* QK = (LAS bf16_t*)(lds + GdLds::QK); LAS bf16_t* Wt = (LAS bf16_t*)(lds + GdLds::WT);
     LAS float* MD = (LAS float*)(lds + GdLds::MD); LAS bf16_t* TD = (LAS bf16_t*)(lds + GdLds::TD); LAS float* Gv = (LAS float*)(lds + GdLds::GV); LAS float* Bv = (LAS float*)(lds + GdLds::BV);
-    const bf16_t* proj = (const bf16_t*)(p.ws + WS_PROJ); const float* psm = (const float*)(p.ws + WS_PSM);
+    LAS bf16_t* RawT = (LAS bf16_t*)(lds + GdLds::RAW);
     const float* cw = p.gdn_conv_w + (size_t)layer * 4 * 768;
     unsigned char* gd = rec_gdn(p, b, c, hu);
     constexpr float L2E = 1.4426950408889634f;
-    const int i0 = c == 0 ? 48 : 0, t0 = 64 * c - 48;
-    __syncthreads();
-    if (wid == 0) { const float* ps = psm + (size_t)(b * TP + max(t0 + lane, 0)) * NSM;
-        float g = -__expf(p.gdn_a_log[layer * 4 + hu]) * softplus_f(ps[hu] + p.gdn_dt_bias[layer * 4 + hu]) * L2E, be = sigmoid_f(ps[4 + hu]); if (lane < i0) { g = 0.f; be = 0.f; }
+    const int i0 = c == 0 ? 48 : 0;
+    const float sva = RR.q.sv[0], svb = RR.q.sv[1];
+    __syncthreads();
+    RR.q.to_lds(RawT, tid);
+    if (v_next >= 0) RR.load(p, v_next, tid);
+    __syncthreads();
+    if (wid == 0) {
+        float g = -__expf(p.gdn_a_log[layer * 4 + hu]) * softplus_f(sva + p.gdn_dt_bias[layer * 4 + hu]) * L2E, be = sigmoid_f(svb); if (lane < i0) { g = 0.f; be = 0.f; }
 #pragma unroll
         for (int o = 1; o < 64; o <<= 1) { const float t = lane_up(g, o, lane); if (lane >= o) g += t; }
         Gv[lane] = g; Bv[lane] = be; }
 #pragma unroll
     for (int n_ = 0; n_ < 3; ++n_) { const int e = tid + 512 * n_; const int ch = e % 192, tr = e / 192, part = ch >> 6, d = ch & 63, chf = part * 256 + hu * 64 + d;
-        const bf16_t* col = proj + (size_t)(b * TP) * NBIG + PC_BQKV + chf;
         const float w0 = cw[chf], w1 = cw[768 + chf], w2 = cw[2 * 768 + chf], w3 = cw[3 * 768 + chf];
-        const int ts = t0 + 8 * tr;
         float raw[11];
 #pragma unroll
-        for (int ii = 0; ii < 11; ++ii) { const int t = ts - 3 + ii; const float v = bf2f(col[(size_t)max(t, 0) * NBIG]); raw[ii] = t >= 0 ? v : 0.f; }
+        for (int ii = 0; ii < 11; ++ii) raw[ii] = bf2f(RawT[(8 * tr + ii) * 192 + ch]);
         LAS float* dst = part == 0 ? Qf : part == 1 ? Kf : Vf;
 #pragma unroll
         for (int ii = 0; ii < 8; ++ii) { const int i = 8 * tr + ii;
@@ -856,183 +906,173 @@
 }
 
 template <int MIX> struct SeqRegs {
-    static constexpr int DK = MIX == 2 ? 128 : 64, NT = DK / 16, NS = DK / 32;
-    bf16x8 qf[MIX == 2 ? 2 : 4 * NS]; u32x2 oi[4]; u32x2 ds[NT]; f32x4 eg[MIX == 2 ? 4 : 1]; f32x4 al[MIX == 0 ? 4 : 1];
-    __device__ __forceinline__ void load(const Params& p, int b, int c, int hp, int hsel, int hd, int ws, int lane, int fq, int wid = 0, int cq = -1) {
-        const unsigned char* base = MIX == 2 ? rec_ssd(p, b, c, hp) : MIX == 0 ? rec_hgrn(p, b, c, hd) : rec_ret(p, b, c, hd);
-        const unsigned char* q = (MIX == 2 && cq >= 0 ? rec_ssd(p, b, cq, hp) : base) + (MIX == 2 ? SS_QF : HR_QF); const unsigned char* o = MIX == 2 ? base + SS_HEAD + (size_t)hsel * 24576 : base + HR_OI;
-        const unsigned char* d = MIX == 2 ? o + 8192 : base + HR_DS; const float* gv = (const float*)(MIX == 2 ? base + SS_VEC + (size_t)hsel * 512 : base + HR_VEC);
-#pragma unroll
-        for (int x = 0; x < (MIX == 2 ? 2 : 4 * NS); ++x) qf[x] = *(const bf16x8*)(q + ((size_t)(MIX == 2 ? 2 * wid + x : x) * 64 + lane) * 16);
+    static constexpr int DK = MIX == 2 ? 128 : 64, NT = DK / 16;
+    u32x2 oi[4]; u32x2 ds[MIX == 1 ? 1 : NT]; f32x4 eg[MIX == 2 ? 4 : 1]; f32x4 al[MIX == 0 ? 4 : 1];
+    __device__ __forceinline__ void load(const Params& p, int b, int c, int hd, int ws, int lane, int fq) {
+        const unsigned char* base = MIX == 2 ? rec_ssd(p, b, c, hd >> 1) : MIX == 0 ? rec_hgrn(p, b, c, hd) : MIX == 1 ? rec_gdn(p, b, c, hd) : rec_ret(p, b, c, hd);
+        const unsigned char* o = MIX == 2 ? base + SS_HEAD + (size_t)(hd & 1) * 24576 : MIX == 1 ? base + GD_U : base + HR_OI;
+        const unsigned char* d = MIX == 2 ? o + 8192 : base + HR_DS; const float* gv = (const float*)(MIX == 2 ? base + SS_VEC + (size_t)(hd & 1) * 512 : MIX == 1 ? base + GD_VEC : base + HR_VEC);
 #pragma unroll
         for (int mi = 0; mi < 4; ++mi) { oi[mi] = *(const u32x2*)(o + ((size_t)(ws * 4 + mi) * 64 + lane) * 8); if (MIX == 2) eg[mi] = *(const f32x4*)(gv + 16 * mi + 4 * fq); }
-#pragma unroll
-        for (int m = 0; m < NT; ++m) ds[m] = *(const u32x2*)(d + ((size_t)(ws * NT + m) * 64 + lane) * 8);
-#pragma unroll
-        for (int m = 0; m < (MIX == 0 ? 4 : 1); ++m) al[m] = MIX == 0 ? *(const f32x4*)(gv + 64 + 16 * m + 4 * fq) : (f32x4){gv[64], 0.f, 0.f, 0.f};
+        if (MIX != 1) {
+#pragma unroll
+            for (int m = 0; m < NT; ++m) ds[m] = *(const u32x2*)(d + ((size_t)(ws * NT + m) * 64 + lane) * 8); }
+#pragma unroll
+        for (int m = 0; m < (MIX == 0 ? 4 : 1); ++m) al[m] = MIX == 0 ? *(const f32x4*)(gv + 64 + 16 * m + 4 * fq) : (f32x4){gv[MIX == 1 ? 128 : 64], 0.f, 0.f, 0.f};
     }
 };
 __device__ __forceinline__ f32x4 unpack_acc(const u32x2& w) { return (f32x4){__uint_as_float(w.x << 16), __uint_as_float(w.x & 0xffff0000u), __uint_as_float(w.y << 16), __uint_as_float(w.y & 0xffff0000u)}; }
-struct GdRegs { bf16x8 w[8], pq[8], qq[8], kk[8]; u32x2 u0[4]; float al;
-    __device__ __forceinline__ void load_a(const unsigned char* gd, int ws, int lane) {
-#pragma unroll
-        for (int x = 0; x < 8; ++x) w[x] = *(const bf16x8*)(gd + GD_W + ((size_t)x * 64 + lane) * 16);
-#pragma unroll
-        for (int m = 0; m < 4; ++m) u0[m] = *(const u32x2*)(gd + GD_U + ((size_t)(ws * 4 + m) * 64 + lane) * 8); }
-    __device__ __forceinline__ void load_b(const unsigned char* gd, int lane, int fq) {
-        const float* gv = (const float*)(gd + GD_VEC);
-#pragma unroll
-        for (int x = 0; x < 8; ++x) { pq[x] = *(const bf16x8*)(gd + GD_P + ((size_t)x * 64 + lane) * 16); qq[x] = *(const bf16x8*)(gd + GD_Q + ((size_t)x * 64 + lane) * 16); }
-        al = gv[128]; }
-    __device__ __forceinline__ void load_k(const unsigned char* gd, int lane) {
-#pragma unroll
-        for (int x = 0; x < 8; ++x) kk[x] = *(const bf16x8*)(gd + GD_K + ((size_t)x * 64 + lane) * 16); }
-};
 template <int MIX>
-__device__ void seq_item(const Params& p, int layer, int b_in, int hp_in, LAS unsigned char* lds) {
-    constexpr int DK = MIX == 2 ? 128 : 64, NT = DK / 16, NS = DK / 32; constexpr bool SINGLE = MIX != 2;
-    const int b = __builtin_amdgcn_readfirstlane(b_in), hp = __builtin_amdgcn_readfirstlane(hp_in);
-    const int tid = opaque_tid(), wid = tid >> 6, lane = tid & 63, fq = lane >> 4, fc = lane & 15;
-    const int hsel = SINGLE ? 0 : wid >> 2, hd = SINGLE ? hp : hp * 2 + hsel, ws = wid & 3; const bool cw = !SINGLE || wid < 4;
-    LAS float* Os = (LAS float*)lds;
-    const bf16_t* projb = (const bf16_t*)(p.ws + WS_PROJ) + (size_t)(b * TP) * NBIG; bf16_t* yb = (bf16_t*)(p.ws + WS_Y) + (size_t)(b * TP) * DM;
+__device__ void seq_item(const Params& p, int layer, int b_in, int hd_in, LAS unsigned char* lds) {
+    constexpr int DK = MIX == 2 ? 128 : 64, NT = DK / 16, NS = DK / 32;
+    constexpr int NFS = MIX == 2 ? 16 : MIX == 1 ? 32 : 8, FPW = NFS / 4;
+    constexpr int YC = MIX == 0 ? 0 : MIX == 1 ? 256 : MIX == 2 ? 512 : 768;
+    const int b = __builtin_amdgcn_readfirstlane(b_in), hd = __builtin_amdgcn_readfirstlane(hd_in);
+    const int tid = opaque_tid(), wid = __builtin_amdgcn_readfirstlane(tid >> 6), lane = tid & 63, fq = lane >> 4, fc = lane & 15;
+    const int ws = wid & 3; const bool cw = wid < 4;
+    const int fs0 = (wid & 3) * FPW;
+    LAS unsigned char* FS = lds;
+    bf16_t* yb = (bf16_t*)(p.ws + WS_Y) + (size_t)(b * TP) * DM + YC + hd * 64 + 16 * ws + fc;
+    auto fbase = [&](int c) -> const unsigned char* { return MIX == 2 ? rec_ssd(p, b, c, hd >> 1) + SS_QF : MIX == 1 ? rec_gdn(p, b, c, hd) + GD_W : (MIX == 0 ? rec_hgrn(p, b, c, hd) : rec_ret(p, b, c, hd)) + HR_QF; };
     f32x4 S[NT];
 #pragma unroll
     for (int m = 0; m < NT; ++m) S[m] = (f32x4){0.f, 0.f, 0.f, 0.f};
     const f32x4 zero4 = (f32x4){0.f, 0.f, 0.f, 0.f};
-    LAS float* NW = Os + 4 * 64 * OSP;
-    if (tid < (SINGLE ? 64 : 128)) { const int cc = (SINGLE ? hp * 64 : hp * 128) + tid; NW[tid] = (MIX == 0 ? p.hgrn_norm_w : MIX == 1 ? p.gdn_norm_w : MIX == 2 ? p.ssd_norm_w : p.ret_norm_w)[layer * 256 + cc]; if (MIX == 3) NW[128 + tid] = p.ret_norm_b[layer * 256 + cc]; }
-    SeqRegs<MIX == 1 ? 0 : MIX> R; GdRegs G;
-    if (cw) { if (MIX == 1) { const unsigned char* g0 = rec_gdn(p, b, 0, hd); G.load_a(g0, ws, lane); G.load_b(g0, lane, fq); G.load_k(g0, lane); } else R.load(p, b, 0, hp, hsel, hd, ws, lane, fq, wid); }
-    LAS unsigned char* QFs = (LAS unsigned char*)(NW + 256);
-    if (MIX == 2) {
-#pragma unroll
-        for (int x = 0; x < 2; ++x) *(LAS bf16x8*)(QFs + ((size_t)(2 * wid + x) * 64 + lane) * 16) = R.qf[x];
-        R.load(p, b, 0, hp, hsel, hd, ws, lane, fq, wid, 1); }
+    SeqRegs<MIX> R; bf16x8 fr[FPW];
+    if (cw) R.load(p, b, 0, hd, ws, lane, fq);
+    else { const unsigned char* f0 = fbase(0); const unsigned char* f1 = fbase(1);
+#pragma unroll
+        for (int x = 0; x < FPW; ++x) fr[x] = *(const bf16x8*)(f0 + ((size_t)(fs0 + x) * 64 + lane) * 16);
+#pragma unroll
+        for (int x = 0; x < FPW; ++x) *(LAS bf16x8*)(FS + ((size_t)(fs0 + x) * 64 + lane) * 16) = fr[x];
+#pragma unroll
+        for (int x = 0; x < FPW; ++x) fr[x] = *(const bf16x8*)(f1 + ((size_t)(fs0 + x) * 64 + lane) * 16); }
     __syncthreads();
     for (int c = 0; c < NCHUNK; ++c) {
         const int i0 = c == 0 ? 48 : 0, t0 = 64 * c - 48, cn = min(c + 1, NCHUNK - 1);
-        LAS float* Ob = Os + ((c & 1) * 2 + hsel) * 64 * OSP;
-        const int zri = tid >> 3, zsg = tid & 7;
-        const bf16_t* zp = projb + (size_t)max(t0 + zri, 0) * NBIG + (MIX == 0 ? PC_AZ : MIX == 1 ? PC_BZ : MIX == 2 ? PC_CZ : PC_DZ) + (MIX == 2 ? hp * 128 + zsg * 16 : hd * 64 + zsg * 8);
-        const u32x4 zr0 = *(const u32x4*)zp, zr1 = SINGLE ? zr0 : *(const u32x4*)(zp + 8);
+        const LAS unsigned char* Fc = FS + (size_t)((c & 1) * NFS) * 1024 + lane * 16;
         if (cw) {
-        bf16x8 Sb[NS];
-#pragma unroll
-        for (int s = 0; s < NS; ++s) Sb[s] = pack_acc2(S[2 * s], S[2 * s + 1]);
-        if (MIX == 1) {
-            const unsigned char* gn = rec_gdn(p, b, cn, hd);
-            bf16x8 ub[2]; f32x4 u[4];
-#pragma unroll
-            for (int m = 0; m < 4; ++m) { u[m] = unpack_acc(G.u0[m]);
-#pragma unroll
-                for (int s = 0; s < 2; ++s) u[m] = mfma16(G.w[m * 2 + s], Sb[s], u[m]); }
-            G.load_a(gn, ws, lane);
-#pragma unroll
-            for (int s = 0; s < 2; ++s) ub[s] = pack_acc2(u[2 * s], u[2 * s + 1]);
-#pragma unroll
-            for (int mi = 0; mi < 4; ++mi) { f32x4 o1 = zero4, o2 = zero4;
-#pragma unroll
-                for (int s = 0; s < 2; ++s) { o1 = mfma16(G.pq[mi * 2 + s], ub[s], o1); o2 = mfma16(G.qq[mi * 2 + s], Sb[s], o2); }
-#pragma unroll
-                for (int r = 0; r < 4; ++r) Ob[(16 * mi + 4 * fq + r) * OSP + 16 * ws + fc] = o1[r] + o2[r]; }
-            const float al = G.al; G.load_b(gn, lane, fq);
-#pragma unroll
-            for (int m = 0; m < 4; ++m) { S[m] = S[m] * al;
-#pragma unroll
-                for (int s = 0; s < 2; ++s) S[m] = mfma16(G.kk[m * 2 + s], ub[s], S[m]); }
-            G.load_k(gn, lane);
+            bf16x8 Sb[NS];
+#pragma unroll
+            for (int s = 0; s < NS; ++s) Sb[s] = pack_acc2(S[2 * s], S[2 * s + 1]);
+            if (MIX == 1) {
+                bf16x8 ub[2]; f32x4 u[4];
+#pragma unroll
+                for (int m = 0; m < 4; ++m) { u[m] = unpack_acc(R.oi[m]);
+#pragma unroll
+                    for (int s = 0; s < 2; ++s) u[m] = mfma16(*(const LAS bf16x8*)(Fc + (m * 2 + s) * 1024), Sb[s], u[m]); }
+#pragma unroll
+                for (int s = 0; s < 2; ++s) ub[s] = pack_acc2(u[2 * s], u[2 * s + 1]);
+#pragma unroll
+                for (int mi = 0; mi < 4; ++mi) { f32x4 o = zero4;
+#pragma unroll
+                    for (int s = 0; s < 2; ++s) { o = mfma16(*(const LAS bf16x8*)(Fc + (16 + mi * 2 + s) * 1024), ub[s], o); o = mfma16(*(const LAS bf16x8*)(Fc + (8 + mi * 2 + s) * 1024), Sb[s], o); }
+#pragma unroll
+                    for (int r = 0; r < 4; ++r) { const int i = 16 * mi + 4 * fq + r; if (i >= i0) yb[(size_t)(t0 + i) * DM] = f2bf(o[r]); } }
+                const float al = R.al[0][0];
+#pragma unroll
+                for (int m = 0; m < 4; ++m) { S[m] = S[m] * al;
+#pragma unroll
+                    for (int s = 0; s < 2; ++s) S[m] = mfma16(*(const LAS bf16x8*)(Fc + (24 + m * 2 + s) * 1024), ub[s], S[m]); }
+            } else {
+#pragma unroll
+                for (int mi = 0; mi < 4; ++mi) { f32x4 o2 = zero4;
+#pragma unroll
+                    for (int s = 0; s < NS; ++s) o2 = mfma16(*(const LAS bf16x8*)(Fc + (mi * NS + s) * 1024), Sb[s], o2);
+                    const f32x4 o1 = unpack_acc(R.oi[mi]);
+#pragma unroll
+                    for (int r = 0; r < 4; ++r) { const int i = 16 * mi + 4 * fq + r; if (i >= i0) yb[(size_t)(t0 + i) * DM] = f2bf(o1[r] + (MIX == 2 ? R.eg[MIX == 2 ? mi : 0][r] : 1.0f) * o2[r]); } }
+#pragma unroll
+                for (int m = 0; m < NT; ++m) { const f32x4 d = unpack_acc(R.ds[MIX == 1 ? 0 : m]);
+#pragma unroll
+                    for (int r = 0; r < 4; ++r) S[m][r] = (MIX == 0 ? R.al[MIX == 0 ? (m & 3) : 0][r] : R.al[0][0]) * S[m][r] + d[r]; }
+            }
+            R.load(p, b, cn, hd, ws, lane, fq);
         } else {
-#pragma unroll
-            for (int mi = 0; mi < 4; ++mi) { f32x4 o2 = zero4;
-#pragma unroll
-                for (int s = 0; s < NS; ++s) o2 = mfma16(MIX == 2 ? *(const LAS bf16x8*)(QFs + ((size_t)((c & 1) * 16 + mi * NS + s) * 64 + lane) * 16) : R.qf[MIX == 2 ? 0 : mi * NS + s], Sb[s], o2);
-                const f32x4 o1 = unpack_acc(R.oi[mi]);
-#pragma unroll
-                for (int r = 0; r < 4; ++r) Ob[(16 * mi + 4 * fq + r) * OSP + 16 * ws + fc] = o1[r] + (MIX == 2 ? R.eg[MIX == 2 ? mi : 0][r] : 1.0f) * o2[r]; }
-#pragma unroll
-            for (int m = 0; m < NT; ++m) { const f32x4 d = unpack_acc(R.ds[m]);
-#pragma unroll
-                for (int r = 0; r < 4; ++r) S[m][r] = (MIX == 0 ? R.al[MIX == 0 ? (m & 3) : 0][r] : R.al[0][0]) * S[m][r] + d[r]; }
-            if (MIX == 2) {
-#pragma unroll
-                for (int x = 0; x < 2; ++x) *(LAS bf16x8*)(QFs + ((size_t)(((c + 1) & 1) * 16 + 2 * wid + x) * 64 + lane) * 16) = R.qf[x]; }
-            R.load(p, b, cn, hp, hsel, hd, ws, lane, fq, wid, MIX == 2 ? min(c + 2, NCHUNK - 1) : -1);
+            const unsigned char* f2 = fbase(min(c + 2, NCHUNK - 1));
+#pragma unroll
+            for (int x = 0; x < FPW; ++x) *(LAS bf16x8*)(FS + ((size_t)(((c + 1) & 1) * NFS + fs0 + x) * 64 + lane) * 16) = fr[x];
+#pragma unroll
+            for (int x = 0; x < FPW; ++x) fr[x] = *(const bf16x8*)(f2 + ((size_t)(fs0 + x) * 64 + lane) * 16);
         }
+        __syncthreads();
+    }
+    if (cw) { float* so = p.out + (MIX == 0 ? O_HGRN_P : MIX == 1 ? O_GDN_P : MIX == 2 ? O_SSD_P : O_RET_P) + (((size_t)layer * NB + b) * 4 + hd) * (DK * 64);
+#pragma unroll
+        for (int m = 0; m < NT; ++m)
+#pragma unroll
+            for (int r = 0; r < 4; ++r) so[(16 * m + 4 * fq + r) * 64 + 16 * ws + fc] = S[m][r]; }
+    if (MIX == 1 || (MIX == 2 && (hd & 1) == 0)) { const bf16_t* projb = (const bf16_t*)(p.ws + WS_PROJ) + (size_t)(b * TP) * NBIG;
+        float* co = p.out + (MIX == 1 ? O_GCONV_P : O_SCONV_P) + ((size_t)layer * NB + b) * 3 * 768; constexpr int NC = MIX == 1 ? 192 : 384;
+        for (int e = tid; e < 3 * NC; e += 512) { const int r = e / NC, ch = e % NC, chf = MIX == 1 ? (ch >> 6) * 256 + hd * 64 + (ch & 63) : (ch >> 7) * 256 + (hd >> 1) * 128 + (ch & 127);
+            co[r * 768 + chf] = bf2f(projb[(size_t)(TP - 3 + r) * NBIG + (MIX == 1 ? PC_BQKV : PC_CXBC) + chf]); } }
+}
+
+__device__ void ph_post(const Params& p_in, int layer, int blk, int nblk) {
+    Params p = p_in; asm volatile("" : "+s"(p.ws), "+s"(p.out));
+    const int tid = opaque_tid(), wid = tid >> 6, lane = tid & 63;
+    const bf16_t* proj = (const bf16_t*)(p.ws + WS_PROJ); bf16_t* y = (bf16_t*)(p.ws + WS_Y);
+    for (int t = blk * 8 + wid; t < MP * 2; t += nblk * 8) { const int row = t >> 1, half = t & 1, ch = half * 512 + lane * 8;
+        const int kind = half * 2 + (lane >> 5), cl = (lane & 31) * 8;
+        const u32x4 ow = *(const u32x4*)(y + (size_t)row * DM + ch);
+        const u32x4 zw = *(const u32x4*)(proj + (size_t)row * NBIG + (kind == 0 ? PC_AZ : kind == 1 ? PC_BZ : kind == 2 ? PC_CZ : PC_DZ) + cl);
+        const float* nwp = (kind == 0 ? p.hgrn_norm_w : kind == 1 ? p.gdn_norm_w : kind == 2 ? p.ssd_norm_w : p.ret_norm_w) + layer * 256 + cl;
+        const f32x4 w0 = *(const f32x4*)nwp, w1 = *(const f32x4*)(nwp + 4);
+        float o[8], z[8]; unpack_bf8(ow, o); unpack_bf8(zw, z);
+        const float nw[8] = {w0[0], w0[1], w0[2], w0[3], w1[0], w1[1], w1[2], w1[3]};
+        if (kind == 2) {
+            float q = 0.f;
+#pragma unroll
+            for (int k = 0; k < 8; ++k) { o[k] *= silu_f(z[k]); q += o[k] * o[k]; }
+            q += lane_xor(q, 1, lane); q += lane_xor(q, 2, lane); q += lane_xor(q, 4, lane); q += lane_xor(q, 8, lane);
+            const float rstd = rsqrtf(q * (1.0f / 128.0f) + EPSF);
+#pragma unroll
+            for (int k = 0; k < 8; ++k) o[k] *= rstd * nw[k];
+        } else if (kind == 3) {
+            const float* nbp = p.ret_norm_b + layer * 256 + cl; const f32x4 b0 = *(const f32x4*)nbp, b1 = *(const f32x4*)(nbp + 4); const float nb[8] = {b0[0], b0[1], b0[2], b0[3], b1[0], b1[1], b1[2], b1[3]};
+            float s = 0.f;
+#pragma unroll
+            for (int k = 0; k < 8; ++k) s += o[k];
+            s += lane_xor(s, 1, lane); s += lane_xor(s, 2, lane); s += lane_xor(s, 4, lane); const float mu = s * (1.0f / 64.0f); float q = 0.f;
+#pragma unroll
+            for (int k = 0; k < 8; ++k) { o[k] -= mu; q += o[k] * o[k]; }
+            q += lane_xor(q, 1, lane); q += lane_xor(q, 2, lane); q += lane_xor(q, 4, lane); const float rstd = rsqrtf(q * (1.0f / 64.0f) + EPSF);
+#pragma unroll
+            for (int k = 0; k < 8; ++k) o[k] = (o[k] * rstd * nw[k] + nb[k]) * silu_f(z[k]);
+        } else {
+            float q = 0.f;
+#pragma unroll
+            for (int k = 0; k < 8; ++k) q += o[k] * o[k];
+            q += lane_xor(q, 1, lane); q += lane_xor(q, 2, lane); q += lane_xor(q, 4, lane); const float rstd = rsqrtf(q * (1.0f / 64.0f) + EPSF);
+#pragma unroll
+            for (int k = 0; k < 8; ++k) o[k] = o[k] * rstd * nw[k] * silu_f(z[k]);
         }
-        if (MIX == 2) {
-            const int ri = tid >> 3, sg = tid & 7;
-            __syncthreads();
-            float o[16], z[16]; unpack_bf8(zr0, z); unpack_bf8(zr1, z + 8); float q = 0.f; const LAS float* Oh = Os + ((c & 1) * 2 + (sg >> 2)) * 64 * OSP + ri * OSP + (sg & 3) * 16;
-#pragma unroll
-            for (int k4 = 0; k4 < 4; ++k4) { const f32x4 v = *(const LAS f32x4*)(Oh + 4 * k4); o[4 * k4] = v[0]; o[4 * k4 + 1] = v[1]; o[4 * k4 + 2] = v[2]; o[4 * k4 + 3] = v[3]; }
-#pragma unroll
-            for (int k = 0; k < 16; ++k) { o[k] *= silu_f(z[k]); q += o[k] * o[k]; }
-            q += lane_xor(q, 1, lane); q += lane_xor(q, 2, lane); q += lane_xor(q, 4, lane);
-            const float rstd = rsqrtf(q * (1.0f / 128.0f) + EPSF); const LAS float* nw = NW + sg * 16;
-#pragma unroll
-            for (int k = 0; k < 16; ++k) o[k] *= rstd * nw[k];
-            if (ri >= i0) { u32x4* yp = (u32x4*)(yb + (size_t)(t0 + ri) * DM + 512 + hp * 128 + sg * 16); yp[0] = pack_bf8(o); yp[1] = pack_bf8(o + 8); }
-        } else {
-            const int ri = tid >> 3, sg = tid & 7;
-            constexpr int YC = MIX == 0 ? 0 : MIX == 1 ? 256 : 768;
-            __syncthreads();
-            float o[8], z[8]; unpack_bf8(zr0, z);
-            { const f32x4 va = *(const LAS f32x4*)(Ob + ri * OSP + sg * 8), vb = *(const LAS f32x4*)(Ob + ri * OSP + sg * 8 + 4); o[0] = va[0]; o[1] = va[1]; o[2] = va[2]; o[3] = va[3]; o[4] = vb[0]; o[5] = vb[1]; o[6] = vb[2]; o[7] = vb[3]; }
-            const LAS float* nw = NW + sg * 8;
-            if (MIX == 3) { float s = 0.f;
-#pragma unroll
-                for (int k = 0; k < 8; ++k) s += o[k];
-                s += lane_xor(s, 1, lane); s += lane_xor(s, 2, lane); s += lane_xor(s, 4, lane); const float mu = s * (1.0f / 64.0f); float q = 0.f;
-#pragma unroll
-                for (int k = 0; k < 8; ++k) { o[k] -= mu; q += o[k] * o[k]; }
-                q += lane_xor(q, 1, lane); q += lane_xor(q, 2, lane); q += lane_xor(q, 4, lane); const float rstd = rsqrtf(q * (1.0f / 64.0f) + EPSF); const LAS float* nb = NW + 128 + sg * 8;
-#pragma unroll
-                for (int k = 0; k < 8; ++k) o[k] = (o[k] * rstd * nw[k] + nb[k]) * silu_f(z[k]);
-            } else { float q = 0.f;
-#pragma unroll
-                for (int k = 0; k < 8; ++k) q += o[k] * o[k];
-                q += lane_xor(q, 1, lane); q += lane_xor(q, 2, lane); q += lane_xor(q, 4, lane); const float rstd = rsqrtf(q * (1.0f / 64.0f) + EPSF);
-#pragma unroll
-                for (int k = 0; k < 8; ++k) o[k] = o[k] * rstd * nw[k] * silu_f(z[k]); }
-            if (ri >= i0) *(u32x4*)(yb + (size_t)(t0 + ri) * DM + YC + hd * 64 + sg * 8) = pack_bf8(o);
-        }
-    }
-    if (cw) { float* so = p.out + (MIX == 0 ? O_HGRN_P : MIX == 1 ? O_GDN_P : MIX == 2 ? O_SSD_P : O_RET_P) + (((size_t)layer * NB + b) * 4 + hd) * (DK * 64);
-#pragma unroll
-        for (int m = 0; m < NT; ++m)
-#pragma unroll
-            for (int r = 0; r < 4; ++r) so[(16 * m + 4 * fq + r) * 64 + 16 * ws + fc] = S[m][r]; }
-    if (MIX == 1 || MIX == 2) { float* co = p.out + (MIX == 1 ? O_GCONV_P : O_SCONV_P) + ((size_t)layer * NB + b) * 3 * 768;
-        for (int e = tid; e < 3 * (SINGLE ? 192 : 384); e += 512) { const int r = e / (SINGLE ? 192 : 384), ch = e % (SINGLE ? 192 : 384), chf = SINGLE ? (ch >> 6) * 256 + hd * 64 + (ch & 63) : (ch >> 7) * 256 + hp * 128 + (ch & 127);
-            co[r * 768 + chf] = bf2f(projb[(size_t)(TP - 3 + r) * NBIG + (MIX == 1 ? PC_BQKV : PC_CXBC) + chf]); } }
+        *(u32x4*)(y + (size_t)row * DM + ch) = pack_bf8(o);
+    }
 }
 
 constexpr int N_MU = 14;
 __device__ void ph_pre(const Params& p_in, int layer, LAS unsigned char* lds_in, int blk, int nblk) {
     Params p = p_in; asm volatile("" : "+s"(p.ws), "+s"(p.out));
     LAS unsigned char* lds = lds_in; asm volatile("" : "+s"(lds));
-    convert_weights(p, layer + 1 < DEPTH ? layer + 1 : -1, layer, (LAS float*)lds, opaque_tid(), blk, nblk);
-    for (int u = blk; u < NB * NCHUNK * 14; u += nblk) { const int t = u / 7, k = u % 7, v = t * 2 + (k & 1), b4 = v / (NCHUNK * 4), c4 = (v >> 2) % NCHUNK, h4 = v & 3;
-#ifndef REP_U0
-#define REP_U0 1
-#define REP_U1 1
-#define REP_U2 1
-#define REP_U3 1
-#endif
-        for (int rep = 0; rep < (k < 2 ? REP_U0 : k < 4 ? REP_U1 : k < 6 ? REP_U2 : REP_U3); ++rep)
-        if (k < 2) hgrn_pre_unit(p, layer, b4, c4, h4, lds);
-        else if (k < 4) ret_pre_unit(p, layer, b4, c4, h4, lds);
-        else if (k < 6) gdn_pre_unit(p, layer, b4, c4, h4, lds);
-        else ssd_pre_unit(p, layer, t / (NCHUNK * 2), (t >> 1) % NCHUNK, t & 1, lds); }
+    const int tid = opaque_tid();
+    convert_weights(p, layer + 1 < DEPTH ? layer + 1 : -1, layer, (LAS float*)lds, tid, blk, nblk);
+    { GdRaw R; int v = blk; if (v < NB * NCHUNK * 4) R.load(p, v, tid);
+        for (; v < NB * NCHUNK * 4; v += nblk) gdn_pre_unit(p, layer, v, v + nblk < NB * NCHUNK * 4 ? v + nblk : -1, R, lds); }
+    { SsRaw R; int t = (blk + 224) % nblk; if (t < NB * NCHUNK * 2) R.load(p, t, tid);
+        for (; t < NB * NCHUNK * 2; t += nblk) ssd_pre_unit(p, layer, t, t + nblk < NB * NCHUNK * 2 ? t + nblk : -1, R, lds); }
+    { HgRaw R; int v = (blk + 192) % nblk; if (v < NB * NCHUNK * 4) R.load(p, v, tid);
+        for (; v < NB * NCHUNK * 4; v += nblk) hgrn_pre_unit(p, layer, v, v + nblk < NB * NCHUNK * 4 ? v + nblk : -1, R, lds); }
+    { RetRaw R; int v = (blk + 160) % nblk; if (v < NB * NCHUNK * 4) R.load(p, v, tid);
+        for (; v < NB * NCHUNK * 4; v += nblk) ret_pre_unit(p, layer, v, v + nblk < NB * NCHUNK * 4 ? v + nblk : -1, R, lds); }
 }
 __device__ void ph_seq(const Params& p_in, int layer, LAS unsigned char* lds_in, int blk, int nblk) {
     Params p = p_in; asm volatile("" : "+s"(p.ws), "+s"(p.out));
     LAS unsigned char* lds = lds_in; asm volatile("" : "+s"(lds));
     LAS float* L = (LAS float*)lds;
-    if (blk < 112) { const int b = blk / 14, k = blk % 14;
-        if (k < 2) seq_item<2>(p, layer, b, k, lds); else if (k < 6) seq_item<1>(p, layer, b, k - 2, lds); else if (k < 10) seq_item<0>(p, layer, b, k - 6, lds); else seq_item<3>(p, layer, b, k - 10, lds); }
-    else for (int d = blk - 112; d < DECB * N_MU; d += nblk - 112) { const int s = NB + d / N_MU, mu = d % N_MU;
+    if (blk < 128) { const int b = blk >> 4, k = blk & 15;
+        if (k < 4) seq_item<2>(p, layer, b, k, lds); else if (k < 8) seq_item<1>(p, layer, b, k - 4, lds); else if (k < 12) seq_item<0>(p, layer, b, k - 8, lds); else seq_item<3>(p, layer, b, k - 12, lds); }
+    else for (int d = blk - 128; d < DECB * N_MU; d += nblk - 128) { const int s = NB + d / N_MU, mu = d % N_MU;
         if (mu < 4) mixer_item<0>(p, layer, s, mu, L); else if (mu < 8) mixer_item<1>(p, layer, s, mu - 4, L); else if (mu < 10) mixer_item<2>(p, layer, s, mu - 8, L); else mixer_item<3>(p, layer, s, mu - 10, L); }
 }
 
@@ -1055,7 +1095,7 @@
 
 constexpr int LDS_STAGE = 160 * 1024 - 256;
 constexpr int LDS_BYTES = LDS_STAGE + 16;
-static_assert(MixLds::END * 4 <= LDS_STAGE && RetLds::END <= LDS_STAGE && SsdLds::END <= LDS_STAGE && 2 * 64 * LDP * 2 <= SsdLds::DT - SsdLds::PS && HgLds::END <= LDS_STAGE && GdLds::END <= LDS_STAGE && pg8::STAGE_BYTES <= LDS_STAGE && 4 * 64 * OSP * 4 + 1024 + 32768 <= LDS_STAGE, "LDS carve");
+static_assert(MixLds::END * 4 <= LDS_STAGE && RetLds::END <= LDS_STAGE && SsdLds::END <= LDS_STAGE && 2 * 64 * LDP * 2 <= SsdLds::DT - SsdLds::PS && HgLds::END <= LDS_STAGE && GdLds::END <= LDS_STAGE && pg8::STAGE_BYTES <= LDS_STAGE && 65536 <= LDS_STAGE, "LDS carve");
 
 __global__ void __launch_bounds__(512, 2) k_mega(Params p) {
     extern __shared__ __attribute__((aligned(16))) unsigned char smem[];
@@ -1093,6 +1133,7 @@
 #endif
         for (int r = 0; r < REP_A; ++r) { ph_pre(p, l, lds, blk, nblk); xcd_barrier(xb); }
         for (int r = 0; r < REP_B; ++r) { ph_seq(p, l, lds, blk, nblk); xcd_barrier(xb); }
+        ph_post(p, l, blk, nblk); xcd_barrier(xb);
         ph_gemm_out(p, l, lds, blk, nblk);
         xcd_barrier(xb);
     }
```

Result: faster. 2.454 ms (-8.1%).
